# Performance work log

Hardware: AMD Instinct MI355X
Metric: run time of the kernel (lower is better)

The kernel has to match this reference:

```python
"""One inference step of a 4-layer hybrid streaming encoder trunk (chunk-causal, CHUNK = 64 frames).

Each layer (weights per layer, nothing shared across layers):
  x += 1/2 * SwiGLU_1(RMSNorm(x))                               (macaron half-step FFN)
  h  = RMSNorm(x); one combined projection h @ w_in -> columns for three head groups:
     A: chunk-windowed GQA (8 q heads / 2 kv heads, window 128 = 2 whole chunks back + own chunk),
        QK-norm, partial rotary (first 32 of 128 dims, theta 5e5), learned per-head attention sinks
     B: chunked attention (4 heads) over own chunk + previous 8 chunks, QK-norm,
        learned relative-position bias indexed by clipped distance (per head)
     M: cross-attention (4 heads) into 256 memory tokens (keys/values from RMSNorm(mem) @ w_mem_kv), QK-norm
  x += concat(A, B, M) @ w_out
  x += 1/2 * SwiGLU_2(RMSNorm(x))                               (macaron half-step FFN)

Inputs:
  x_prompt (BATCH, SEQ, D_MODEL), x_sample (DEC_BATCH, DEC_SEQ, D_MODEL)
  cache_a_k, cache_a_v   (DEPTH, DEC_BATCH, min(WINDOW, PAST_LEN), H_A_KV, HEAD_DIM)
  cache_b_k, cache_b_v   (DEPTH, DEC_BATCH, min(BAND_ROWS, PAST_LEN), H_B, HEAD_DIM)
  cache_mem_k, cache_mem_v (DEPTH, DEC_BATCH, N_MEM, H_M, HEAD_DIM)
  mem_prompt (BATCH, N_MEM, D_MODEL), then weights stacked over DEPTH.
Output tuple:
  y_prompt (BATCH, SEQ, D_MODEL), y_sample (DEC_BATCH, DEC_SEQ, D_MODEL),
  new_a_k_prompt, new_a_v_prompt     (DEPTH, BATCH, min(WINDOW, SEQ), H_A_KV, HEAD_DIM)
  new_b_k_prompt, new_b_v_prompt     (DEPTH, BATCH, min(BAND_ROWS, SEQ), H_B, HEAD_DIM)
  new_mem_k_prompt, new_mem_v_prompt (DEPTH, BATCH, N_MEM, H_M, HEAD_DIM)
  new_a_k_sample, new_a_v_sample     (DEPTH, DEC_BATCH, DEC_SEQ, H_A_KV, HEAD_DIM)
  new_b_k_sample, new_b_v_sample     (DEPTH, DEC_BATCH, DEC_SEQ, H_B, HEAD_DIM)
"""
import jax, jax.numpy as jnp
from jax import lax

D_MODEL = 2048
BATCH = 8
SEQ = 4096
DEPTH = 4
DEC_BATCH = 8
DEC_SEQ = 32
PAST_LEN = 1024

CHUNK = 64
HEAD_DIM = 128
H_A = 8
H_A_KV = 2
WINDOW = 128
WIN_CHUNKS = WINDOW // CHUNK
H_B = 4
BAND_CHUNKS = 8
BAND_ROWS = BAND_CHUNKS * CHUNK
REL_CLIP = 128
H_M = 4
N_MEM = 256
MIX_WIDTH = (H_A + H_B + H_M) * HEAD_DIM
IN_COLS = (H_A + 2 * H_A_KV + 3 * H_B + H_M) * HEAD_DIM
ROT_DIM = HEAD_DIM // 4
ROPE_THETA = 500000.0
D_FF = ((8 * D_MODEL // 3 + 127) // 128) * 128
EPS = 1e-6


def rms_norm(x, g):
    xf = x.astype(jnp.float32)
    y = xf * lax.rsqrt(jnp.mean(xf * xf, axis=-1, keepdims=True) + EPS)
    return (y * g.astype(jnp.float32)).astype(x.dtype)


def swiglu(h, w_i, w_o):
    gate, up = jnp.split(h @ w_i, 2, axis=-1)
    return (jax.nn.silu(gate) * up) @ w_o


def rope_partial(x, pos):
    half = ROT_DIM // 2
    inv_freq = ROPE_THETA ** (-jnp.arange(half, dtype=jnp.float32) / half)
    ang = pos.astype(jnp.float32)[:, None] * inv_freq[None, :]
    cos = jnp.cos(ang)[None, :, None, :]
    sin = jnp.sin(ang)[None, :, None, :]
    xf = x.astype(jnp.float32)
    x1, x2, rest = xf[..., :half], xf[..., half:ROT_DIM], xf[..., ROT_DIM:]
    out = jnp.concatenate([x1 * cos - x2 * sin, x2 * cos + x1 * sin, rest], axis=-1)
    return out.astype(x.dtype)


def rel_bias_matrix(table):
    band = BAND_ROWS + CHUNK
    i = jnp.arange(CHUNK)[:, None]
    j = jnp.arange(band)[None, :]
    dist = BAND_ROWS + i - j
    idx = jnp.clip(dist, -REL_CLIP, REL_CLIP) + REL_CLIP
    return table[:, idx].astype(jnp.float32)[:, None]


def chunk_band_attention(q, k, v, k_past, v_past, n_past_chunks, sinks, bias):
    '''Chunk-causal band attention: every query of chunk c reads all valid keys of chunks
    c - n_past_chunks .. c. q (b, t, hq, d); k, v (b, t, hk, d); k_past, v_past (b, lp, hk, d)
    are the newest lp <= n_past_chunks*CHUNK earlier rows (lp = 0 for a new stream).
    sinks: (hq,) learned sink logits or None; bias: (hk, g, CHUNK, band) or None.'''
    b, t, hq, d = q.shape
    hk = k.shape[2]
    g = hq // hk
    p_rows = n_past_chunks * CHUNK
    lp = k_past.shape[1]
    n_chunks = -(-t // CHUNK)
    tp = n_chunks * CHUNK
    band = p_rows + CHUNK

    def pad_rows(x_past, x_new):
        zl = jnp.zeros((b, p_rows - lp, hk, d), x_new.dtype)
        zr = jnp.zeros((b, tp - t, hk, d), x_new.dtype)
        return jnp.concatenate([zl, x_past.astype(x_new.dtype), x_new, zr], axis=1)

    kk = pad_rows(k_past, k)
    vv = pad_rows(v_past, v)
    idx = jnp.arange(p_rows + tp)
    valid = (idx >= p_rows - lp) & (idx < p_rows + t)
    qq = jnp.pad(q, ((0, 0), (0, tp - t), (0, 0), (0, 0))).reshape(b, n_chunks, CHUNK, hk, g, d)
    qq = jnp.moveaxis(qq, 1, 0)
    scale = d ** -0.5
    if sinks is not None:
        sink = sinks.astype(jnp.float32).reshape(hk, g)[None, :, :, None, None]

    def one_chunk(args):
        c, qb = args
        start = c * CHUNK
        kb = lax.dynamic_slice_in_dim(kk, start, band, axis=1)
        vb = lax.dynamic_slice_in_dim(vv, start, band, axis=1)
        mb = lax.dynamic_slice_in_dim(valid, start, band)
        s = jnp.einsum('bqhgd,bkhd->bhgqk', qb.astype(jnp.float32), kb.astype(jnp.float32)) * scale
        if bias is not None:
            s = s + bias[None]
        s = jnp.where(mb[None, None, None, None, :], s, -jnp.inf)
        if sinks is not None:
            m = jnp.maximum(jnp.max(s, axis=-1, keepdims=True), sink)
            e = jnp.exp(s - m)
            p = e / (jnp.sum(e, axis=-1, keepdims=True) + jnp.exp(sink - m))
        else:
            p = jax.nn.softmax(s, axis=-1)
        return jnp.einsum('bhgqk,bkhd->bqhgd', p.astype(vb.dtype), vb)

    out = lax.map(one_chunk, (jnp.arange(n_chunks), qq))
    out = jnp.moveaxis(out, 0, 1).reshape(b, tp, hq, d)
    return out[:, :t]


def memory_kv(mem, g_norm, w_kv, g_k):
    b, n, _ = mem.shape
    m = rms_norm(mem, g_norm) @ w_kv
    mk, mv = jnp.split(m, 2, axis=-1)
    mk = rms_norm(mk.reshape(b, n, H_M, HEAD_DIM), g_k)
    return mk, mv.reshape(b, n, H_M, HEAD_DIM)


def memory_attention(q, mk, mv):
    s = jnp.einsum('bqhd,bmhd->bhqm', q.astype(jnp.float32), mk.astype(jnp.float32)) * (HEAD_DIM ** -0.5)
    p = jax.nn.softmax(s, axis=-1)
    return jnp.einsum('bhqm,bmhd->bqhd', p.astype(mv.dtype), mv.astype(q.dtype))


def trunk_layer(x, pos, a_k_past, a_v_past, b_k_past, b_v_past, mem_k, mem_v, lw):
    (g_ff1, w1i, w1o, g_mix, w_in_l, qk_g, sinks, rel_tab, w_out_l, g_ff2, w2i, w2o) = lw
    b, t, _ = x.shape
    x = x + 0.5 * swiglu(rms_norm(x, g_ff1), w1i, w1o)
    h = rms_norm(x, g_mix)
    proj = h @ w_in_l
    sizes = (H_A * HEAD_DIM, H_A_KV * HEAD_DIM, H_A_KV * HEAD_DIM,
             H_B * HEAD_DIM, H_B * HEAD_DIM, H_B * HEAD_DIM)
    points = []
    acc = 0
    for s_ in sizes:
        acc += s_
        points.append(acc)
    qa, ka, va, qb, kb, vb, qm = jnp.split(proj, points, axis=-1)

    def heads(z, n):
        return z.reshape(b, t, n, HEAD_DIM)

    qa = rope_partial(rms_norm(heads(qa, H_A), qk_g[0]), pos)
    ka = rope_partial(rms_norm(heads(ka, H_A_KV), qk_g[1]), pos)
    va = heads(va, H_A_KV)
    qb = rms_norm(heads(qb, H_B), qk_g[2])
    kb = rms_norm(heads(kb, H_B), qk_g[3])
    vb = heads(vb, H_B)
    qm = rms_norm(heads(qm, H_M), qk_g[4])

    o_a = chunk_band_attention(qa, ka, va, a_k_past, a_v_past, WIN_CHUNKS, sinks, None)
    o_b = chunk_band_attention(qb, kb, vb, b_k_past, b_v_past, BAND_CHUNKS, None, rel_bias_matrix(rel_tab))
    o_m = memory_attention(qm, mem_k, mem_v)
    o = jnp.concatenate([o_a.reshape(b, t, -1), o_b.reshape(b, t, -1), o_m.reshape(b, t, -1)], axis=-1)
    x = x + o @ w_out_l
    x = x + 0.5 * swiglu(rms_norm(x, g_ff2), w2i, w2o)
    return x, ka, va, kb, vb


def setup_inputs(seed: int = 0) -> dict:
    key = jax.random.key(seed)
    ks = jax.random.split(key, 32)
    f32 = jnp.float32
    la = min(WINDOW, PAST_LEN)
    lb = min(BAND_ROWS, PAST_LEN)

    def nrm(k, shape, scale=1.0):
        return jax.random.normal(k, shape, f32) * scale

    def gain(k, shape):
        return 1.0 + 0.05 * jax.random.normal(k, shape, f32)

    return {
        'x_prompt': nrm(ks[0], (BATCH, SEQ, D_MODEL)),
        'x_sample': nrm(ks[1], (DEC_BATCH, DEC_SEQ, D_MODEL)),
        'cache_a_k': nrm(ks[2], (DEPTH, DEC_BATCH, la, H_A_KV, HEAD_DIM)),
        'cache_a_v': nrm(ks[3], (DEPTH, DEC_BATCH, la, H_A_KV, HEAD_DIM)),
        'cache_b_k': nrm(ks[4], (DEPTH, DEC_BATCH, lb, H_B, HEAD_DIM)),
        'cache_b_v': nrm(ks[5], (DEPTH, DEC_BATCH, lb, H_B, HEAD_DIM)),
        'cache_mem_k': nrm(ks[6], (DEPTH, DEC_BATCH, N_MEM, H_M, HEAD_DIM)),
        'cache_mem_v': nrm(ks[7], (DEPTH, DEC_BATCH, N_MEM, H_M, HEAD_DIM)),
        'mem_prompt': nrm(ks[8], (BATCH, N_MEM, D_MODEL)),
        'norm_ff1': gain(ks[9], (DEPTH, D_MODEL)),
        'w_ff1_in': nrm(ks[10], (DEPTH, D_MODEL, 2 * D_FF), D_MODEL ** -0.5),
        'w_ff1_out': nrm(ks[11], (DEPTH, D_FF, D_MODEL), D_FF ** -0.5),
        'norm_mix': gain(ks[12], (DEPTH, D_MODEL)),
        'w_in': nrm(ks[13], (DEPTH, D_MODEL, IN_COLS), D_MODEL ** -0.5),
        'qk_gain': gain(ks[14], (DEPTH, 6, HEAD_DIM)),
        'attn_sinks': nrm(ks[15], (DEPTH, H_A), 0.5),
        'rel_bias': nrm(ks[16], (DEPTH, H_B, 2 * REL_CLIP + 1), 0.1),
        'norm_mem': gain(ks[17], (DEPTH, D_MODEL)),
        'w_mem_kv': nrm(ks[18], (DEPTH, D_MODEL, 2 * H_M * HEAD_DIM), D_MODEL ** -0.5),
        'w_out': nrm(ks[19], (DEPTH, MIX_WIDTH, D_MODEL), MIX_WIDTH ** -0.5),
        'norm_ff2': gain(ks[20], (DEPTH, D_MODEL)),
        'w_ff2_in': nrm(ks[21], (DEPTH, D_MODEL, 2 * D_FF), D_MODEL ** -0.5),
        'w_ff2_out': nrm(ks[22], (DEPTH, D_FF, D_MODEL), D_FF ** -0.5),
    }


def reference(x_prompt, x_sample, cache_a_k, cache_a_v, cache_b_k, cache_b_v, cache_mem_k, cache_mem_v,
              mem_prompt, norm_ff1, w_ff1_in, w_ff1_out, norm_mix, w_in, qk_gain, attn_sinks, rel_bias,
              norm_mem, w_mem_kv, w_out, norm_ff2, w_ff2_in, w_ff2_out):
    b_p, t_p, _ = x_prompt.shape
    t_s = x_sample.shape[1]
    pos_p = jnp.arange(t_p, dtype=jnp.int32)
    pos_s = PAST_LEN + jnp.arange(t_s, dtype=jnp.int32)
    keep_a = min(WINDOW, t_p)
    keep_b = min(BAND_ROWS, t_p)
    empty_a = jnp.zeros((b_p, 0, H_A_KV, HEAD_DIM), x_prompt.dtype)
    empty_b = jnp.zeros((b_p, 0, H_B, HEAD_DIM), x_prompt.dtype)
    xp, xs = x_prompt, x_sample
    ak_p, av_p, bk_p, bv_p, mk_p, mv_p = [], [], [], [], [], []
    ak_s, av_s, bk_s, bv_s = [], [], [], []
    for l in range(DEPTH):
        lw = (norm_ff1[l], w_ff1_in[l], w_ff1_out[l], norm_mix[l], w_in[l], qk_gain[l], attn_sinks[l],
              rel_bias[l], w_out[l], norm_ff2[l], w_ff2_in[l], w_ff2_out[l])
        mk, mv = memory_kv(mem_prompt, norm_mem[l], w_mem_kv[l], qk_gain[l, 5])
        xp, ka, va, kb, vb = trunk_layer(xp, pos_p, empty_a, empty_a, empty_b, empty_b, mk, mv, lw)
        ak_p.append(ka[:, t_p - keep_a:])
        av_p.append(va[:, t_p - keep_a:])
        bk_p.append(kb[:, t_p - keep_b:])
        bv_p.append(vb[:, t_p - keep_b:])
        mk_p.append(mk)
        mv_p.append(mv)
        xs, ka, va, kb, vb = trunk_layer(xs, pos_s, cache_a_k[l], cache_a_v[l], cache_b_k[l], cache_b_v[l],
                                         cache_mem_k[l], cache_mem_v[l], lw)
        ak_s.append(ka)
        av_s.append(va)
        bk_s.append(kb)
        bv_s.append(vb)
    return (xp, xs,
            jnp.stack(ak_p), jnp.stack(av_p), jnp.stack(bk_p), jnp.stack(bv_p),
            jnp.stack(mk_p), jnp.stack(mv_p),
            jnp.stack(ak_s), jnp.stack(av_s), jnp.stack(bk_s), jnp.stack(bv_s))
```

## Files before the change

kernel.hip:

```cpp
#include <hip/hip_runtime.h>
#include <cstdio>
#include <cstdint>

__device__ __forceinline__ int lane_id_opaque() { int l; asm volatile("v_mbcnt_lo_u32_b32 %0, -1, 0\n\tv_mbcnt_hi_u32_b32 %0, -1, %0" : "=v"(l)); return l; }
template <int M> __device__ __forceinline__ float swz_xor(float v) { return __int_as_float(__builtin_amdgcn_ds_swizzle(__float_as_int(v), (M << 10) | 0x1f)); }

namespace pg8 {
#define PG8_LAS __attribute__((address_space(3)))
typedef unsigned short bf16_t;
typedef short bf16x8 __attribute__((ext_vector_type(8)));
typedef float f32x4 __attribute__((ext_vector_type(4)));
typedef unsigned u32x4 __attribute__((ext_vector_type(4)));
constexpr int BM = 256, BK = 64, HALF = 128, HTB = HALF * BK * 2  , STAGE_BYTES = 8 * HTB, NXCD = 8, WGM = 8;

__host__ __device__ __forceinline__ int lds_byte(int r, int c) { const int st = (r >> 4) * 2 + (c >> 5), rr = r & 15, cc = c & 31, ob = rr * 64 + cc * 2; return st * 1024 + (ob ^ (((ob >> 9) & 1) << 5)); }
__host__ __device__ __forceinline__ void stage_rc(int b, int& R, int& C) { const int st = b / 1024, sb = b % 1024, swz = sb ^ (((sb >> 9) & 1) << 5); R = (st >> 1) * 16 + swz / 64; C = (st & 1) * 32 + (swz % 64) / 2; }
__host__ __device__ __forceinline__ int perm32(int rho) { const int n = rho >> 4, i = rho & 15; return 8 * (i >> 2) + 4 * n + (i & 3); }

struct Unit { int pm, pn; };
struct Gemm { const bf16_t* A; const bf16_t* Bt; int M, N, K; };

struct StaticOrder {
    int nM, nN, nwg, G, c;
    __host__ __device__ void init(int M, int N, int G_, int c_) { nM = M / BM; nN = N / BM; nwg = nM * nN; G = G_; c = c_; }
    __host__ __device__ bool next(int i, Unit& u) const {
        const long L = (long)i * G + c; if (L >= nwg) return false;
        int wgid = (int)L; { const int q = nwg / NXCD, r = nwg % NXCD, xcd = wgid % NXCD, off = wgid / NXCD; wgid = (xcd < r ? xcd * (q + 1) : r * (q + 1) + (xcd - r) * q) + off; }
        const int nig = WGM * nN, gid = wgid / nig, fm = gid * WGM, gsz = (nM - fm) < WGM ? (nM - fm) : WGM;
        u.pm = fm + ((wgid % nig) % gsz); u.pn = (wgid % nig) / gsz; return true;
    }
    __device__ __forceinline__ void a_ready(const Unit&) const {}
    __device__ __forceinline__ void done(const Unit&) const {}
};

__device__ __forceinline__ unsigned cvt_pk_bf16(float lo, float hi) { unsigned r; asm volatile("v_cvt_pk_bf16_f32 %0, %1, %2" : "=v"(r) : "v"(lo), "v"(hi)); return r; }

template <class Epi, class Sched, bool ALIGN_EPI = false, bool SP2 = false>
__device__ __forceinline__ void gemm_phase(PG8_LAS unsigned char* lds, const Gemm g, const Sched& S, const Epi& E, const int wid) {
    const int lane = lane_id_opaque();
    const int tid = wid * 64 + lane, wr = wid >> 2, wc = wid & 3, fr = lane & 15, fq = lane >> 4;
    const int K = g.K, nt = K / BK;
    unsigned voffA[2], voffB[2];
#pragma unroll
    for (int i = 0; i < 2; ++i) { int R, C; stage_rc(tid * 16 + i * 8192, R, C); const int Rb = Epi::PERM ? ((R & ~31) + perm32(R & 31)) : R;
        voffA[i] = (unsigned)(R * K + C) * 2u; voffB[i] = (unsigned)(Rb * K + C) * 2u; }
    const size_t kstep = (size_t)(BK * 2);
    const size_t hstep = (size_t)HALF * K * 2;
    const size_t tstep = 2 * hstep;
    const unsigned ldsw = (unsigned)wid * 1024u;
    const int aoff = lds_byte(wr * 64 + fr, fq * 8), boff = lds_byte(wc * 32 + fr, fq * 8);
#define PG8_SA(b, h) (((b) * 2 + (h)) * HTB)
#define PG8_SB(b, h) ((4 + (b) * 2 + (h)) * HTB)
#define PG8_STAGE(bufoff, gbase, voff) do { _Pragma("unroll") for (int _i = 0; _i < 2; ++_i) \
        __builtin_amdgcn_global_load_lds((const unsigned*)((const char*)(gbase) + (voff)[_i]), (PG8_LAS unsigned*)(lds + (bufoff) + ldsw + _i * 8192), 16, 0, 0); } while (0)
#define PG8_LDA(dst, b, h) do { _Pragma("unroll") for (int m = 0; m < 4; ++m) _Pragma("unroll") for (int k = 0; k < 2; ++k) dst[m][k] = *(const PG8_LAS bf16x8*)(lds + PG8_SA(b, h) + aoff + m * 2048 + k * 1024); } while (0)
#define PG8_LDB(dst, b, h) do { _Pragma("unroll") for (int n = 0; n < 2; ++n) _Pragma("unroll") for (int k = 0; k < 2; ++k) dst[n][k] = *(const PG8_LAS bf16x8*)(lds + PG8_SB(b, h) + boff + n * 2048 + k * 1024); } while (0)
#define PG8_MMA(ai, bj, At, Bt) do { __builtin_amdgcn_s_setprio(1); _Pragma("unroll") for (int m = 0; m < 4; ++m) _Pragma("unroll") for (int n = 0; n < 2; ++n) _Pragma("unroll") for (int k = 0; k < 2; ++k) \
        acc[ai][bj][m][n] = __builtin_amdgcn_mfma_f32_16x16x32_bf16(Bt[n][k], At[m][k], acc[ai][bj][m][n], 0, 0, 0); __builtin_amdgcn_s_setprio(0); } while (0)
#define PG8_WAIT_V(n) asm volatile("s_waitcnt vmcnt(" #n ")" ::: "memory")
#define PG8_WAIT_L(n) asm volatile("s_waitcnt lgkmcnt(" #n ")" ::: "memory")
#define PG8_BAR __builtin_amdgcn_s_barrier()
#define PG8_SCHED __builtin_amdgcn_sched_barrier(0)
    Unit cur, nxt; int ui = 0;
    if (!S.next(0, cur)) return;
    f32x4 acc[2][2][4][2];
#pragma unroll
    for (int a = 0; a < 2; ++a)
#pragma unroll
        for (int b = 0; b < 2; ++b)
#pragma unroll
            for (int m = 0; m < 4; ++m)
#pragma unroll
                for (int n = 0; n < 2; ++n) acc[a][b][m][n] = (f32x4){0.f, 0.f, 0.f, 0.f};
    bf16x8 At[4][2], B0[2][2], B1[2][2];
    const char* cA = (const char*)g.A + (size_t)cur.pm * tstep; const char* cB = (const char*)g.Bt + (size_t)cur.pn * tstep;
    S.a_ready(cur);
    if constexpr (SP2) {
        PG8_STAGE(PG8_SB(0, 0), cB, voffB); PG8_STAGE(PG8_SB(0, 1), cB + hstep, voffB); PG8_STAGE(PG8_SA(0, 0), cA, voffA); PG8_STAGE(PG8_SA(0, 1), cA + hstep, voffA);
        if (wr == 1) PG8_BAR;
        PG8_WAIT_V(2); PG8_BAR;
        PG8_STAGE(PG8_SB(1, 0), cB + kstep, voffB); PG8_STAGE(PG8_SA(1, 0), cA + kstep, voffA); PG8_STAGE(PG8_SB(1, 1), cB + hstep + kstep, voffB);
        PG8_WAIT_V(6); PG8_BAR;
    } else {
        PG8_STAGE(PG8_SB(0, 0), cB, voffB); PG8_STAGE(PG8_SA(0, 0), cA, voffA); PG8_STAGE(PG8_SB(0, 1), cB + hstep, voffB); PG8_STAGE(PG8_SA(0, 1), cA + hstep, voffA);
        if (wr == 1) PG8_BAR;
        PG8_WAIT_V(4); PG8_BAR;
        PG8_STAGE(PG8_SB(1, 0), cB + kstep, voffB); PG8_STAGE(PG8_SA(1, 0), cA + kstep, voffA); PG8_STAGE(PG8_SB(1, 1), cB + hstep + kstep, voffB);
        PG8_WAIT_V(6); PG8_BAR;
    }
    for (;;) {
        const bool has_next = S.next(ui + 1, nxt);
        const char* nA = has_next ? (const char*)g.A + (size_t)nxt.pm * tstep : cA; const char* nB = has_next ? (const char*)g.Bt + (size_t)nxt.pn * tstep : cB;
        for (int t = 0; t < nt; t += 2) {
            const bool last = (t == nt - 2);
            const char* a1 = cA + (size_t)(t + 1) * kstep;
            const char* a2 = last ? nA : cA + (size_t)(t + 2) * kstep; const char* b2 = last ? nB : cB + (size_t)(t + 2) * kstep;
            const char* a3 = a2 + kstep; const char* b3 = b2 + kstep;
            if (last && has_next) S.a_ready(nxt);
            if constexpr (SP2) {
            PG8_LDB(B0, 0, 0); PG8_LDB(B1, 0, 1); PG8_SCHED; PG8_LDA(At, 0, 0); PG8_STAGE(PG8_SA(1, 1), a1 + hstep, voffA);
            PG8_WAIT_V(8); PG8_WAIT_L(0); PG8_BAR; PG8_MMA(0, 0, At, B0); PG8_MMA(0, 1, At, B1); PG8_BAR; PG8_SCHED;
            PG8_LDA(At, 0, 1); PG8_STAGE(PG8_SB(0, 0), b2, voffB); PG8_STAGE(PG8_SB(0, 1), b2 + hstep, voffB); PG8_STAGE(PG8_SA(0, 0), a2, voffA);
            PG8_WAIT_V(8); PG8_WAIT_L(0); PG8_BAR; PG8_MMA(1, 0, At, B0); PG8_MMA(1, 1, At, B1); PG8_BAR; PG8_SCHED;
            PG8_LDB(B0, 1, 0); PG8_LDB(B1, 1, 1); PG8_SCHED; PG8_LDA(At, 1, 0); PG8_STAGE(PG8_SA(0, 1), a2 + hstep, voffA);
            PG8_WAIT_V(8); PG8_WAIT_L(0); PG8_BAR; PG8_MMA(0, 0, At, B0); PG8_MMA(0, 1, At, B1); PG8_BAR; PG8_SCHED;
            PG8_LDA(At, 1, 1); PG8_STAGE(PG8_SB(1, 0), b3, voffB); PG8_STAGE(PG8_SB(1, 1), b3 + hstep, voffB); PG8_STAGE(PG8_SA(1, 0), a3, voffA);
            PG8_WAIT_V(8); PG8_WAIT_L(0); PG8_BAR; PG8_MMA(1, 0, At, B0); PG8_MMA(1, 1, At, B1); PG8_BAR; PG8_SCHED;
            } else {
            PG8_LDB(B0, 0, 0); PG8_SCHED; PG8_LDA(At, 0, 0); PG8_STAGE(PG8_SA(1, 1), a1 + hstep, voffA);
            PG8_WAIT_L(8); PG8_BAR; PG8_WAIT_L(0); PG8_MMA(0, 0, At, B0); PG8_BAR; PG8_SCHED;
            PG8_LDB(B1, 0, 1); PG8_STAGE(PG8_SB(0, 0), b2, voffB);
            PG8_BAR; PG8_WAIT_L(0); PG8_MMA(0, 1, At, B1); PG8_BAR;
            PG8_LDA(At, 0, 1); PG8_STAGE(PG8_SA(0, 0), a2, voffA);
            PG8_BAR; PG8_WAIT_L(0); PG8_MMA(1, 0, At, B0); PG8_BAR; PG8_SCHED;
            PG8_STAGE(PG8_SB(0, 1), b2 + hstep, voffB);
            PG8_WAIT_V(6); PG8_BAR; PG8_MMA(1, 1, At, B1); PG8_BAR;
            PG8_LDB(B0, 1, 0); PG8_SCHED; PG8_LDA(At, 1, 0); PG8_STAGE(PG8_SA(0, 1), a2 + hstep, voffA);
            PG8_WAIT_L(8); PG8_BAR; PG8_WAIT_L(0); PG8_MMA(0, 0, At, B0); PG8_BAR; PG8_SCHED;
            PG8_LDB(B1, 1, 1); PG8_STAGE(PG8_SB(1, 0), b3, voffB);
            PG8_BAR; PG8_WAIT_L(0); PG8_MMA(0, 1, At, B1); PG8_BAR;
            PG8_LDA(At, 1, 1); PG8_STAGE(PG8_SA(1, 0), a3, voffA);
            PG8_BAR; PG8_WAIT_L(0); PG8_MMA(1, 0, At, B0); PG8_BAR; PG8_SCHED;
            PG8_STAGE(PG8_SB(1, 1), b3 + hstep, voffB);
            PG8_WAIT_V(6); PG8_BAR; PG8_MMA(1, 1, At, B1); PG8_BAR;
            }
        }
        if constexpr (ALIGN_EPI) { if (wr == 0) PG8_BAR; }
        E(acc, cur, wr, wc, fr, fq); S.done(cur);
        if (!has_next) break;
#pragma unroll
        for (int a = 0; a < 2; ++a)
#pragma unroll
            for (int b = 0; b < 2; ++b)
#pragma unroll
                for (int m = 0; m < 4; ++m)
#pragma unroll
                    for (int n = 0; n < 2; ++n) acc[a][b][m][n] = (f32x4){0.f, 0.f, 0.f, 0.f};
        cur = nxt; cA = nA; cB = nB; ++ui;
        if constexpr (ALIGN_EPI) { if (wr == 1) PG8_BAR; }
    }
    PG8_WAIT_V(0);
    if constexpr (!ALIGN_EPI) { if (wr == 0) PG8_BAR; }
    PG8_BAR;
#undef PG8_SA
#undef PG8_SB
#undef PG8_STAGE
#undef PG8_LDA
#undef PG8_LDB
#undef PG8_MMA
#undef PG8_WAIT_V
#undef PG8_WAIT_L
#undef PG8_BAR
#undef PG8_SCHED
}
}

constexpr int DM = 2048, NBATCH = 8, SEQ = 4096, DEPTH = 4, SBATCH = 8, SSEQ = 32, PAST = 1024;
constexpr int HD = 128, NMEM = 256;
constexpr int INC = 3584, DFF = 5504, MIXW = 2048;
constexpr int MP = NBATCH * SEQ, MS = SBATCH * SSEQ, MT = MP + MS;
constexpr int MMEM = NBATCH * NMEM;
constexpr int C_QA = 0, C_KA = 1024, C_VA = 1280, C_QB = 1536, C_KB = 2048, C_VB = 2560, C_QM = 3072;
constexpr float EPS = 1e-6f;
constexpr float LOG2E = 1.4426950408889634f;

constexpr size_t O_YP = 0;
constexpr size_t O_YS = O_YP + (size_t)MP * DM;
constexpr size_t O_AKP = O_YS + (size_t)MS * DM;
constexpr size_t O_AVP = O_AKP + (size_t)DEPTH * NBATCH * 128 * 2 * HD;
constexpr size_t O_BKP = O_AVP + (size_t)DEPTH * NBATCH * 128 * 2 * HD;
constexpr size_t O_BVP = O_BKP + (size_t)DEPTH * NBATCH * 512 * 4 * HD;
constexpr size_t O_MKP = O_BVP + (size_t)DEPTH * NBATCH * 512 * 4 * HD;
constexpr size_t O_MVP = O_MKP + (size_t)DEPTH * NBATCH * NMEM * 4 * HD;
constexpr size_t O_AKS = O_MVP + (size_t)DEPTH * NBATCH * NMEM * 4 * HD;
constexpr size_t O_AVS = O_AKS + (size_t)DEPTH * SBATCH * SSEQ * 2 * HD;
constexpr size_t O_BKS = O_AVS + (size_t)DEPTH * SBATCH * SSEQ * 2 * HD;
constexpr size_t O_BVS = O_BKS + (size_t)DEPTH * SBATCH * SSEQ * 4 * HD;
constexpr size_t O_END = O_BVS + (size_t)DEPTH * SBATCH * SSEQ * 4 * HD;
static_assert(O_END == 96468992, "output size");

constexpr size_t MiB = 1u << 20;
constexpr size_t WS_CTL = 0, CTL_ZERO_BYTES = 1 * MiB;
constexpr size_t SZ_W1A = (size_t)2 * DFF * DM * 2, SZ_W1B = (size_t)DM * DFF * 2, SZ_WIN = (size_t)INC * DM * 2, SZ_WOUT = (size_t)DM * MIXW * 2;
constexpr size_t LW_W1A = 0, LW_W1B = LW_W1A + SZ_W1A, LW_WIN = LW_W1B + SZ_W1B, LW_WOUT = LW_WIN + SZ_WIN, LW_W2A = LW_WOUT + SZ_WOUT, LW_W2B = LW_W2A + SZ_W1A, LW_END = LW_W2B + SZ_W1B;
constexpr size_t WS_W = 2 * MiB;
constexpr size_t WS_WMEM = WS_W + DEPTH * LW_END;
constexpr size_t WS_H = WS_WMEM + (size_t)DEPTH * 1024 * DM * 2;
constexpr size_t WS_AMEM = WS_H + (size_t)MT * DM * 2;
constexpr size_t WS_MKB = WS_AMEM + (size_t)MMEM * DM * 2;
constexpr size_t WS_MVB = WS_MKB + (size_t)DEPTH * MMEM * 512 * 2;
constexpr size_t WS_CAK = WS_MVB + (size_t)DEPTH * MMEM * 512 * 2;
constexpr size_t N_CA = (size_t)DEPTH * SBATCH * 128 * 2 * HD, N_CB = (size_t)DEPTH * SBATCH * 512 * 4 * HD, N_CM = (size_t)DEPTH * SBATCH * NMEM * 4 * HD;
constexpr size_t WS_CAV = WS_CAK + N_CA * 2, WS_CBK = WS_CAV + N_CA * 2, WS_CBV = WS_CBK + N_CB * 2, WS_CMK = WS_CBV + N_CB * 2, WS_CMV = WS_CMK + N_CM * 2;
constexpr size_t WS_HID = WS_CMV + N_CM * 2;
constexpr size_t WS_PROJ = WS_HID, WS_OB = WS_PROJ + (size_t)MT * INC * 2;
constexpr size_t SZ_HID = (size_t)MT * DFF * 2, SZ_PO = (size_t)MT * INC * 2 + (size_t)MT * DM * 2;
constexpr size_t WS_END = WS_HID + (SZ_HID > SZ_PO ? SZ_HID : SZ_PO);
static_assert(WS_END < (size_t)1400 * MiB, "workspace budget");
static_assert(WS_W % 256 == 0 && LW_END % 256 == 0 && WS_H % 256 == 0 && WS_HID % 256 == 0 && WS_OB % 256 == 0, "alignment");

constexpr int CW_BAR = 4096;
constexpr int RING_BYTES = 131072, LDSCTL_OFF = RING_BYTES, MISC_OFF = LDSCTL_OFF + 320, LDS_BYTES = 147456;
constexpr int NWAVES = 8;

#define GAS __attribute__((address_space(1)))
#define LAS __attribute__((address_space(3)))
typedef unsigned short bf16;
typedef unsigned v4u __attribute__((ext_vector_type(4)));
typedef float f32x4 __attribute__((ext_vector_type(4)));
typedef short bf16x8 __attribute__((ext_vector_type(8)));
#define LDS_WAIT() asm volatile("s_waitcnt lgkmcnt(0)" ::: "memory")
#define VM_WAIT() asm volatile("s_waitcnt vmcnt(0)" ::: "memory")
__device__ __forceinline__ unsigned pk2(float lo, float hi) { return pg8::cvt_pk_bf16(lo, hi); }
__device__ __forceinline__ float bf_lo(unsigned w) { return __uint_as_float(w << 16); }
__device__ __forceinline__ float bf_hi(unsigned w) { return __uint_as_float(w & 0xffff0000u); }

#define XB_TMO      128
#define XB_XCNT(j)  (256  + 64 * (j))
#define XB_XSUB(j)  (1280 + 64 * (j))
#define XB_XGEN(j)  (2304 + 64 * (j))
#define XB_TOP      3328
#define XB_TOPGEN   3392
#define XCD_BAR_WORDS 3456
#define XB_SPIN_CAP (1u << 18)
__device__ __forceinline__ unsigned xb_ld(unsigned* p)              { return __hip_atomic_load(p, __ATOMIC_RELAXED, __HIP_MEMORY_SCOPE_AGENT); }
__device__ __forceinline__ unsigned xb_add(unsigned* p, unsigned v) { return __hip_atomic_fetch_add(p, v, __ATOMIC_RELAXED, __HIP_MEMORY_SCOPE_AGENT); }
__device__ __forceinline__ unsigned xb_xcc_id() { return (unsigned)__builtin_amdgcn_s_getreg((3 << 11) | 20) & 0xFu; }
#define XB_SPIN(cond, bar) do { unsigned _sp = 0; while (cond) { __builtin_amdgcn_s_sleep(1); \
    if ((++_sp & 255u) == 0u) { if (xb_ld(&(bar)[XB_TMO])) break; if (_sp > XB_SPIN_CAP) { atomicAdd(&(bar)[XB_TMO], 1u); break; } } } } while (0)
struct XcdBarrier { unsigned* bar; unsigned x; volatile LAS unsigned* st; };
__device__ __forceinline__ XcdBarrier xcd_barrier_post(unsigned* bar, volatile LAS unsigned* st) {
    XcdBarrier b; b.bar = bar; b.x = xb_xcc_id(); b.st = st;
    if (threadIdx.x == 0) (void)xb_add(&bar[XB_XCNT(b.x)], 1u);
    return b;
}
__device__ __forceinline__ void xcd_barrier_complete(unsigned* bar, unsigned x, unsigned& nloc, unsigned& nx) {
    const unsigned G = gridDim.x * gridDim.y * gridDim.z;
    unsigned sum, cnt, mine, sp = 0u;
    for (;;) {
        sum = 0u; cnt = 0u; mine = 0u;
#pragma unroll
        for (unsigned j = 0; j < 16; ++j) { const unsigned c = xb_ld(&bar[XB_XCNT(j)]); sum += c; cnt += (c > 0u) ? 1u : 0u; mine = (j == x) ? c : mine; }
        if (sum == G) break;
        __builtin_amdgcn_s_sleep(1);
        if ((++sp & 255u) == 0u) { if (xb_ld(&bar[XB_TMO])) break; if (sp > XB_SPIN_CAP) { atomicAdd(&bar[XB_TMO], 1u); break; } }
    }
    nloc = mine > 0u ? mine : 1u; nx = cnt > 0u ? cnt : 1u;
}
__device__ __forceinline__ void xcd_barrier(const XcdBarrier& b) {
    asm volatile("s_waitcnt vmcnt(0)" ::: "memory");
    __syncthreads();
    if (threadIdx.x == 0) {
        unsigned* bar = b.bar;
        __builtin_amdgcn_s_waitcnt(0);
        unsigned nloc = b.st[0], nx = b.st[1];
        if (nloc == 0u) { xcd_barrier_complete(bar, b.x, nloc, nx); b.st[0] = nloc; b.st[1] = nx; }
        const unsigned old = xb_add(&bar[XB_XSUB(b.x)], 1u);
        const unsigned gen = old / nloc;
        if (old + 1u == (gen + 1u) * nloc) {
            __builtin_amdgcn_fence(__ATOMIC_RELEASE, "agent");
            asm volatile("s_waitcnt vmcnt(0)" ::: "memory");
            const unsigned og = xb_add(&bar[XB_TOP], 1u);
            const unsigned tg = og / nx;
            if (og + 1u == (tg + 1u) * nx) xb_add(&bar[XB_TOPGEN], 1u);
            else XB_SPIN(xb_ld(&bar[XB_TOPGEN]) == tg, bar);
            __builtin_amdgcn_fence(__ATOMIC_ACQUIRE, "agent");
            xb_add(&bar[XB_XGEN(b.x)], 1u);
            asm volatile("s_waitcnt vmcnt(0)" ::: "memory");
        } else {
            XB_SPIN(xb_ld(&bar[XB_XGEN(b.x)]) == gen, bar);
            __builtin_amdgcn_fence(__ATOMIC_ACQUIRE, "agent");
            asm volatile("s_waitcnt vmcnt(0)" ::: "memory");
        }
    }
    __syncthreads();
}

struct EpiSwiGLU {
    static constexpr bool PERM = true, AFTER_DRAIN = false;
    bf16* O;
    __device__ __forceinline__ void operator()(const pg8::f32x4 (&acc)[2][2][4][2], const pg8::Unit& u, int wr, int wc, int fr, int fq) const {
        const int row0 = u.pm * 256 + wr * 64 + fr, col0 = u.pn * 128 + wc * 32 + 8 * fq;
#pragma unroll
        for (int ai = 0; ai < 2; ++ai)
#pragma unroll
            for (int m = 0; m < 4; ++m) {
                bf16* rowp = O + (size_t)(row0 + ai * 128 + m * 16) * DFF + col0;
                float h[8];
#pragma unroll
                for (int n = 0; n < 2; ++n)
#pragma unroll
                    for (int j = 0; j < 4; ++j) { const float g = acc[ai][0][m][n][j], up = acc[ai][1][m][n][j];
                        const float e = __builtin_amdgcn_exp2f(-g * LOG2E); h[n * 4 + j] = g * __builtin_amdgcn_rcpf(1.0f + e) * up; }
                v4u w; w.x = pk2(h[0], h[1]); w.y = pk2(h[2], h[3]); w.z = pk2(h[4], h[5]); w.w = pk2(h[6], h[7]);
                *(v4u*)rowp = w; }
    }
};
struct EpiResid {
    static constexpr bool PERM = false, AFTER_DRAIN = false;
    const float* resP; const float* resS; float* dst; float scale;
    __device__ __forceinline__ void operator()(const pg8::f32x4 (&acc)[2][2][4][2], const pg8::Unit& u, int wr, int wc, int fr, int fq) const {
        const int rloc = wr * 64 + fr, col0 = u.pn * 256 + wc * 32 + 4 * fq;
        const float* rb = (u.pm < MP / 256) ? resP + (size_t)u.pm * 256 * DM : resS;
        float* db = dst + (size_t)u.pm * 256 * DM;
#pragma unroll
        for (int ai = 0; ai < 2; ++ai)
#pragma unroll
            for (int m = 0; m < 4; ++m) { const size_t off = (size_t)(rloc + ai * 128 + m * 16) * DM + col0;
#pragma unroll
                for (int bj = 0; bj < 2; ++bj)
#pragma unroll
                    for (int n = 0; n < 2; ++n) { const f32x4 r = *(const f32x4*)(rb + off + bj * 128 + n * 16); *(f32x4*)(db + off + bj * 128 + n * 16) = r + acc[ai][bj][m][n] * scale; }
                asm volatile("" ::: "memory"); }
    }
};
struct EpiProj {
    static constexpr bool PERM = true, AFTER_DRAIN = false;
    bf16* O;
    __device__ __forceinline__ void operator()(const pg8::f32x4 (&acc)[2][2][4][2], const pg8::Unit& u, int wr, int wc, int fr, int fq) const {
        const int row0 = u.pm * 256 + wr * 64 + fr, col0 = u.pn * 256 + wc * 32 + 8 * fq;
#pragma unroll
        for (int ai = 0; ai < 2; ++ai)
#pragma unroll
            for (int m = 0; m < 4; ++m) { bf16* rowp = O + (size_t)(row0 + ai * 128 + m * 16) * INC + col0;
#pragma unroll
                for (int bj = 0; bj < 2; ++bj) { const f32x4 v0 = acc[ai][bj][m][0], v1 = acc[ai][bj][m][1];
                    v4u w; w.x = pk2(v0[0], v0[1]); w.y = pk2(v0[2], v0[3]); w.z = pk2(v1[0], v1[1]); w.w = pk2(v1[2], v1[3]);
                    *(v4u*)(rowp + bj * 128) = w; } }
    }
};
struct EpiMem {
    static constexpr bool PERM = false, AFTER_DRAIN = false;
    float* outK;
    __device__ __forceinline__ void operator()(const pg8::f32x4 (&acc)[2][2][4][2], const pg8::Unit& u, int wr, int wc, int fr, int fq) const {
        const int l = u.pn >> 2, part = (u.pn >> 1) & 1, half = u.pn & 1;
        float* base = outK + (size_t)part * (O_MVP - O_MKP) + (size_t)l * MMEM * 512 + (size_t)u.pm * 256 * 512;
        const int rloc = wr * 64 + fr, col0 = half * 256 + wc * 32 + 4 * fq;
#pragma unroll
        for (int ai = 0; ai < 2; ++ai)
#pragma unroll
            for (int m = 0; m < 4; ++m) { float* rowp = base + (size_t)(rloc + ai * 128 + m * 16) * 512 + col0;
#pragma unroll
                for (int bj = 0; bj < 2; ++bj)
#pragma unroll
                    for (int n = 0; n < 2; ++n) *(f32x4*)(rowp + bj * 128 + n * 16) = acc[ai][bj][m][n]; }
    }
};

__device__ __forceinline__ float wave_sum(float v) {
    v += swz_xor<1>(v); v += swz_xor<2>(v); v += swz_xor<4>(v); v += swz_xor<8>(v); v += swz_xor<16>(v);
    auto rr = __builtin_amdgcn_permlane32_swap(__float_as_uint(v), __float_as_uint(v), false, false);
    return __uint_as_float(rr[0]) + __uint_as_float(rr[1]);
}
__device__ __forceinline__ float sum16(float v) {
    v += swz_xor<1>(v); v += swz_xor<2>(v); v += swz_xor<4>(v); v += swz_xor<8>(v); return v;
}
__device__ __forceinline__ void tr_item(const float* W, int N, int K, bf16* WT, int k0, int nsrc0, int ndst0, const float* gs, LAS float* scr, int lane) {
#pragma unroll 8
    for (int i = 0; i < 32; ++i) { const int kk = 2 * i + (lane >> 5); float v = W[(size_t)(k0 + kk) * N + nsrc0 + (lane & 31)]; if (gs) v *= gs[k0 + kk]; scr[kk * 33 + (lane & 31)] = v; }
    LDS_WAIT(); asm volatile("" ::: "memory");
    const int c = lane & 7;
#pragma unroll
    for (int j = 0; j < 4; ++j) { const int n = (lane >> 3) + 8 * j; const LAS float* s = scr + (8 * c) * 33 + n;
        v4u o; o.x = pk2(s[0 * 33], s[1 * 33]); o.y = pk2(s[2 * 33], s[3 * 33]); o.z = pk2(s[4 * 33], s[5 * 33]); o.w = pk2(s[6 * 33], s[7 * 33]);
        *(GAS v4u*)(WT + (size_t)(ndst0 + n) * K + k0 + 8 * c) = o; }
    LDS_WAIT(); asm volatile("" ::: "memory");
}
__device__ __forceinline__ void rms_row_to_bf16(const float* xrow, const float* g, bf16* orow, int lane) {
    const GAS f32x4* xr = (const GAS f32x4*)xrow + lane;
    f32x4 v[8]; float s = 0.f;
#pragma unroll
    for (int j = 0; j < 8; ++j) { v[j] = xr[64 * j]; s += (v[j].x * v[j].x + v[j].y * v[j].y) + (v[j].z * v[j].z + v[j].w * v[j].w); }
    const float rstd = 1.0f / sqrtf(wave_sum(s) * (1.f / DM) + EPS);
    GAS unsigned long long* o8 = (GAS unsigned long long*)orow + lane;
#pragma unroll
    for (int j = 0; j < 8; ++j) { f32x4 gg = (f32x4){1.f, 1.f, 1.f, 1.f}; if (g) gg = ((const GAS f32x4*)g)[lane + 64 * j];
        o8[64 * j] = (unsigned long long)pk2(v[j].x * rstd * gg.x, v[j].y * rstd * gg.y) | ((unsigned long long)pk2(v[j].z * rstd * gg.z, v[j].w * rstd * gg.w) << 32); }
}

__constant__ double ROPE_REV[16] = {0.15915494309189535, 0.0700865215877985, 0.03086376340470123, 0.013591370636193905, 0.005985185712713705, 0.002635675898667414,
    0.001160663641240061, 0.0005111175045375439, 0.00022507907903927653, 9.911730936901935e-05, 4.364795279280289e-05, 1.9221100684944863e-05,
    8.464330808241401e-06, 3.727408601915352e-06, 1.6414262627950345e-06, 7.228293068832865e-07};

namespace att {
typedef short s16x4 __attribute__((ext_vector_type(4)));
typedef float f32x16 __attribute__((ext_vector_type(16)));
typedef unsigned u32x4 __attribute__((ext_vector_type(4)));
#define KSWZ(row, colB) ((row) * 256 + ((colB) ^ (((row) & 7) << 4)))
__device__ __forceinline__ int crow(int r, int hi) { return (r & 3) + 8 * (r >> 2) + 4 * hi; }
__device__ __forceinline__ int v_st(int k, int c) { const int kk = (k & ~0xC) | ((k & 4) << 1) | ((k & 8) >> 1); return ((kk >> 3) * 4 + (c >> 5)) * 512 + ((kk & 7) * 32 + (c & 31)) * 2; }
__device__ __forceinline__ int v_rd_base(int lane) { return ((lane & 3) << 3) | (((lane >> 2) & 3) << 6) | (((lane >> 4) & 1) << 5) | (((lane >> 5) & 1) << 8); }
constexpr int v_rd_off(int d0, int ks, int half) { return d0 * 512 + ks * 4096 + half * 2048; }
template <int OFF> __device__ __forceinline__ s16x4 tr_read(int vb) {
    s16x4 r; asm volatile("ds_read_b64_tr_b16 %0, %1 offset:%2" : "=&v"(r) : "v"(vb), "i"(OFF) : "memory"); return r;
}
template <int D0> __device__ __forceinline__ void pv_one(f32x16& od, int vb, bf16x8 pa0, bf16x8 pa1, bf16x8 pa2, bf16x8 pa3) {
    const s16x4 l0 = tr_read<v_rd_off(D0, 0, 0)>(vb), h0 = tr_read<v_rd_off(D0, 0, 1)>(vb), l1 = tr_read<v_rd_off(D0, 1, 0)>(vb), h1 = tr_read<v_rd_off(D0, 1, 1)>(vb);
    const s16x4 l2 = tr_read<v_rd_off(D0, 2, 0)>(vb), h2 = tr_read<v_rd_off(D0, 2, 1)>(vb), l3 = tr_read<v_rd_off(D0, 3, 0)>(vb), h3 = tr_read<v_rd_off(D0, 3, 1)>(vb);
    asm volatile("s_waitcnt lgkmcnt(0)" ::: "memory"); __builtin_amdgcn_sched_barrier(0);
#define PKV(L, H) (bf16x8){L[0], L[1], L[2], L[3], H[0], H[1], H[2], H[3]}
    od = __builtin_amdgcn_mfma_f32_32x32x16_bf16(pa0, PKV(l0, h0), od, 0, 0, 0);
    od = __builtin_amdgcn_mfma_f32_32x32x16_bf16(pa1, PKV(l1, h1), od, 0, 0, 0);
    od = __builtin_amdgcn_mfma_f32_32x32x16_bf16(pa2, PKV(l2, h2), od, 0, 0, 0);
    od = __builtin_amdgcn_mfma_f32_32x32x16_bf16(pa3, PKV(l3, h3), od, 0, 0, 0);
#undef PKV
}
struct Params {
    const bf16* q; bf16* o; int ldq; int active;
    const bf16 *k0, *v0; int ld0, n0;
    const bf16 *k1, *v1; int ld1, nv1;
    int ntile, tlo, thi;
    float m0, l0;
    int bias, tboff, i0;
};
__device__ __forceinline__ void unit(LAS unsigned char* lds, const Params& P, LAS float* tab, const float* tabsrc, const int wid) {
    const int lane = lane_id_opaque();
    const int tid = wid * 64 + lane, r32 = lane & 31, hi = lane >> 5;
    if (tabsrc != nullptr && tid < 257) tab[tid] = tabsrc[tid] * LOG2E;
    LAS float* wsf = (LAS float*)(lds + 65536 + wid * 256); LAS float* li_l = wsf; LAS float* al_l = wsf + 32;
    const int ldsbase = (int)(unsigned)(uintptr_t)lds;
    bf16x8 qr[8];
    if (P.active) {
        const bf16* Qw = P.q + (size_t)r32 * P.ldq + hi * 8;
#pragma unroll
        for (int d0 = 0; d0 < 8; ++d0) qr[d0] = *(const bf16x8*)(Qw + d0 * 16);
    } else {
#pragma unroll
        for (int d0 = 0; d0 < 8; ++d0) qr[d0] = (bf16x8){0, 0, 0, 0, 0, 0, 0, 0};
    }
    float m_reg = P.m0, l_reg = P.l0;
    f32x16 o[4];
#pragma unroll
    for (int d = 0; d < 4; ++d)
#pragma unroll
        for (int r = 0; r < 16; ++r) o[d][r] = 0.f;
    const int sr = tid >> 4, sc = (tid & 15) * 8;
    const int vst0 = v_st(sr, sc), vst1 = v_st(32 + sr, sc), kst0 = KSWZ(sr, sc * 2), kst1 = KSWZ(32 + sr, sc * 2);
    bf16x8 ks0, ks1, vs0, vs1;
    const bf16x8 zero8 = (bf16x8){0, 0, 0, 0, 0, 0, 0, 0};
#define ATT_LOAD(t) do { const bool s0 = (t) < P.n0; const bf16* kp = s0 ? P.k0 + (size_t)(t) * 64 * P.ld0 : P.k1; const bf16* vp = s0 ? P.v0 + (size_t)(t) * 64 * P.ld0 : P.v1; \
        const int ld = s0 ? P.ld0 : P.ld1, nv = s0 ? 64 : P.nv1; \
        ks0 = zero8; ks1 = zero8; vs0 = zero8; vs1 = zero8; \
        if (sr < nv) { ks0 = *(const bf16x8*)(kp + (size_t)sr * ld + sc); vs0 = *(const bf16x8*)(vp + (size_t)sr * ld + sc); } \
        if (32 + sr < nv) { ks1 = *(const bf16x8*)(kp + (size_t)(32 + sr) * ld + sc); vs1 = *(const bf16x8*)(vp + (size_t)(32 + sr) * ld + sc); } } while (0)
    const int NT = P.ntile;
    ATT_LOAD(0);
    for (int t = 0; t < NT; ++t) {
        const int buf = t & 1;
        asm volatile("s_waitcnt vmcnt(0)" ::: "memory");
        LAS unsigned char* Kb = lds + buf * 16384; LAS unsigned char* Vb = lds + 32768 + buf * 16384;
        *(LAS bf16x8*)(Kb + kst0) = ks0; *(LAS bf16x8*)(Kb + kst1) = ks1; *(LAS bf16x8*)(Vb + vst0) = vs0; *(LAS bf16x8*)(Vb + vst1) = vs1;
        if (t + 1 < NT) ATT_LOAD(t + 1);
        __syncthreads();
        if (P.active && t >= P.tlo && t <= P.thi) {
            f32x16 p0, p1;
#pragma unroll
            for (int r = 0; r < 16; ++r) { p0[r] = 0.f; p1[r] = 0.f; }
#pragma unroll
            for (int d0 = 0; d0 < 8; ++d0) { const int cb = (d0 * 16 + hi * 8) * 2;
                const bf16x8 b0 = *(const LAS bf16x8*)(Kb + KSWZ(r32, cb)); const bf16x8 b1 = *(const LAS bf16x8*)(Kb + KSWZ(32 + r32, cb));
                p0 = __builtin_amdgcn_mfma_f32_32x32x16_bf16(b0, qr[d0], p0, 0, 0, 0);
                p1 = __builtin_amdgcn_mfma_f32_32x32x16_bf16(b1, qr[d0], p1, 0, 0, 0); }
            constexpr float C = 0.088388347648318440f * LOG2E;
            if (P.bias) {
                const int tb = t - P.tboff;
                if (tb <= 5) { const float bc = tab[256];
#pragma unroll
                    for (int r = 0; r < 16; ++r) { p0[r] = fmaf(p0[r], C, bc); p1[r] = fmaf(p1[r], C, bc); } }
                else { const int base = 512 - 64 * tb + P.i0 + r32 + 128;
#pragma unroll
                    for (int r = 0; r < 16; ++r) { const int kk = crow(r, hi); int i0x = base - kk, i1x = base - kk - 32; i0x = i0x > 256 ? 256 : i0x; i1x = i1x > 256 ? 256 : i1x;
                        p0[r] = fmaf(p0[r], C, tab[i0x]); p1[r] = fmaf(p1[r], C, tab[i1x]); } }
            } else {
#pragma unroll
                for (int r = 0; r < 16; ++r) { p0[r] *= C; p1[r] *= C; }
            }
            const int nv = (t < P.n0) ? 64 : P.nv1;
            if (nv < 64) {
#pragma unroll
                for (int r = 0; r < 16; ++r) { const int kk = crow(r, hi); if (kk >= nv) p0[r] = -1e30f; if (kk + 32 >= nv) p1[r] = -1e30f; }
            }
            float pmax = p0[0];
#pragma unroll
            for (int r = 1; r < 16; ++r) pmax = fmaxf(pmax, p0[r]);
#pragma unroll
            for (int r = 0; r < 16; ++r) pmax = fmaxf(pmax, p1[r]);
            { auto rr = __builtin_amdgcn_permlane32_swap(__float_as_uint(pmax), __float_as_uint(pmax), false, false);
              pmax = fmaxf(__uint_as_float(rr[0]), __uint_as_float(rr[1])); }
            const float mn = fmaxf(m_reg, pmax); const float alpha = __builtin_amdgcn_exp2f(m_reg - mn); m_reg = mn;
            float ps = 0.f;
#pragma unroll
            for (int r = 0; r < 16; ++r) { p0[r] = __builtin_amdgcn_exp2f(p0[r] - mn); p1[r] = __builtin_amdgcn_exp2f(p1[r] - mn); ps += p0[r] + p1[r]; }
            { auto rr = __builtin_amdgcn_permlane32_swap(__float_as_uint(ps), __float_as_uint(ps), false, false);
              ps = __uint_as_float(rr[0]) + __uint_as_float(rr[1]); }
            l_reg = l_reg * alpha + ps;
            if (__any(alpha < 1.f)) { if (hi == 0) al_l[r32] = alpha; asm volatile("s_waitcnt lgkmcnt(0)" ::: "memory");
#pragma unroll
                for (int r = 0; r < 16; ++r) { const float a = al_l[crow(r, hi)];
#pragma unroll
                    for (int d = 0; d < 4; ++d) o[d][r] *= a; } }
            bf16x8 pa0, pa1, pa2, pa3;
#define PK4(P_, BASE, OUT) do { unsigned a0 = pk2(P_[BASE + 0], P_[BASE + 1]), a1 = pk2(P_[BASE + 2], P_[BASE + 3]);   \
    unsigned b0 = pk2(P_[BASE + 4], P_[BASE + 5]), b1 = pk2(P_[BASE + 6], P_[BASE + 7]);                              \
    auto r0 = __builtin_amdgcn_permlane32_swap(a0, b0, false, false); auto r1 = __builtin_amdgcn_permlane32_swap(a1, b1, false, false); \
    u32x4 w = {r0[0], r1[0], r0[1], r1[1]}; OUT = __builtin_bit_cast(bf16x8, w); } while (0)
            PK4(p0, 0, pa0); PK4(p0, 8, pa1); PK4(p1, 0, pa2); PK4(p1, 8, pa3);
#undef PK4
            const int vb = ldsbase + 32768 + buf * 16384 + v_rd_base(lane);
            pv_one<0>(o[0], vb, pa0, pa1, pa2, pa3); pv_one<1>(o[1], vb, pa0, pa1, pa2, pa3); pv_one<2>(o[2], vb, pa0, pa1, pa2, pa3); pv_one<3>(o[3], vb, pa0, pa1, pa2, pa3);
        }
    }
#undef ATT_LOAD
    if (P.active) {
        if (hi == 0) li_l[r32] = l_reg; asm volatile("s_waitcnt lgkmcnt(0)" ::: "memory");
#pragma unroll
        for (int r = 0; r < 16; ++r) { const int orow = crow(r, hi); const float rl = __builtin_amdgcn_rcpf(li_l[orow]);
            bf16* op = P.o + (size_t)orow * MIXW + r32;
#pragma unroll
            for (int d0 = 0; d0 < 4; ++d0) op[d0 * 32] = (bf16)(pk2(o[d0][r] * rl, 0.f) & 0xffffu); }
    }
    __syncthreads();
}
}

struct Args { const float* in[23]; float* out; unsigned char* ws; };
enum { I_XP = 0, I_XS, I_CAK, I_CAV, I_CBK, I_CBV, I_CMK, I_CMV, I_MEM, I_NFF1, I_WFF1I, I_WFF1O, I_NMIX, I_WIN, I_QKG, I_SINK, I_REL, I_NMEM, I_WMEM, I_WOUT, I_NFF2, I_WFF2I, I_WFF2O };

#define CAS __attribute__((address_space(4)))
__global__ void __launch_bounds__(NWAVES * 64, 2) enc_fwd(Args args) {
    extern __shared__ __attribute__((aligned(16))) unsigned char lds_raw[];
    LAS unsigned char* lds = (LAS unsigned char*)lds_raw;
    volatile LAS unsigned* MISC = (volatile LAS unsigned*)(lds + MISC_OFF);
    const int G0 = gridDim.x, bx0 = blockIdx.x, wave0 = __builtin_amdgcn_readfirstlane((int)threadIdx.x >> 6);
    unsigned char* const ws0 = args.ws; float* const out0 = args.out;
    const float* const CAS* const ain0 = (const float* const CAS*)__builtin_amdgcn_kernarg_segment_ptr();
#define PHASE_IDS() \
    const int lane = lane_id_opaque(); \
    int G = G0, bx = bx0, wave = wave0; unsigned long long ws_i = (unsigned long long)ws0, out_i = (unsigned long long)out0; const float* const CAS* ain = ain0; \
    asm volatile("" : "+s"(G), "+s"(bx), "+s"(wave), "+s"(ws_i), "+s"(out_i), "+s"(ain)); \
    unsigned char* const ws = (unsigned char*)(GAS unsigned char*)ws_i; float* const out = (float*)(GAS float*)out_i;     \
    const int tid = wave * 64 + lane, vcu = (G % 8 == 0) ? (bx % 8) * (G / 8) + bx / 8 : bx, NGW = G * NWAVES, gw = vcu * NWAVES + wave; \
    (void)tid; (void)gw; (void)NGW; (void)out; (void)ain; (void)ws
#define WSP(off) ((bf16*)(ws + (off)))
#define AIN(i) ((const float*)(const GAS float*)ain[i])
    for (int u = threadIdx.x; u < (LDS_BYTES - LDSCTL_OFF) / 4; u += NWAVES * 64) ((LAS unsigned*)(lds + LDSCTL_OFF))[u] = 0u;
    __syncthreads();
    XcdBarrier bar = xcd_barrier_post((unsigned*)(ws0 + WS_CTL) + CW_BAR, MISC + 8);
#define GRID_BAR() xcd_barrier(bar)

    {
        PHASE_IDS();
        LAS float* scr = (LAS float*)(lds + wave * 16384);
        constexpr int IT_A = (DM / 64) * (2 * DFF / 32), IT_B = (DFF / 64) * (DM / 32), IT_IN = (DM / 64) * (INC / 32), IT_OUT = (MIXW / 64) * (DM / 32), IT_MEM = (DM / 64) * (1024 / 32);
        constexpr int IT_L = 2 * IT_A + 2 * IT_B + IT_IN + IT_OUT + IT_MEM;
        for (int it = gw; it < DEPTH * IT_L; it += NGW) {
            const int l = it / IT_L; int r = it % IT_L;
            unsigned char* lw = ws + WS_W + (size_t)l * LW_END;
            if (r < 2 * IT_A) {
                const int f = r / IT_A; r -= f * IT_A;
                const float* W = (f ? AIN(I_WFF2I) : AIN(I_WFF1I)) + (size_t)l * DM * 2 * DFF; bf16* WT = (bf16*)(lw + (f ? LW_W2A : LW_W1A));
                const int nblk = 2 * DFF / 32, kb = r / nblk, nb = r % nblk, nd = nb * 32;
                const int ns = ((nd & 255) >> 7) * DFF + (nd >> 8) * 128 + (nd & 127);
                tr_item(W, 2 * DFF, DM, WT, kb * 64, ns, nd, nullptr, scr, lane); continue; }
            r -= 2 * IT_A;
            if (r < 2 * IT_B) {
                const int f = r / IT_B; r -= f * IT_B;
                const float* W = (f ? AIN(I_WFF2O) : AIN(I_WFF1O)) + (size_t)l * DFF * DM; bf16* WT = (bf16*)(lw + (f ? LW_W2B : LW_W1B));
                const int nblk = DM / 32, kb = r / nblk, nb = r % nblk;
                tr_item(W, DM, DFF, WT, kb * 64, nb * 32, nb * 32, nullptr, scr, lane); continue; }
            r -= 2 * IT_B;
            if (r < IT_IN) { const float* W = AIN(I_WIN) + (size_t)l * DM * INC; bf16* WT = (bf16*)(lw + LW_WIN);
                const int nblk = INC / 32, kb = r / nblk, nb = r % nblk;
                tr_item(W, INC, DM, WT, kb * 64, nb * 32, nb * 32, nullptr, scr, lane); continue; }
            r -= IT_IN;
            if (r < IT_OUT) { const float* W = AIN(I_WOUT) + (size_t)l * MIXW * DM; bf16* WT = (bf16*)(lw + LW_WOUT);
                const int nblk = DM / 32, kb = r / nblk, nb = r % nblk;
                tr_item(W, DM, MIXW, WT, kb * 64, nb * 32, nb * 32, nullptr, scr, lane); continue; }
            r -= IT_OUT;
            { const float* W = AIN(I_WMEM) + (size_t)l * DM * 1024; bf16* WT = WSP(WS_WMEM) + (size_t)l * 1024 * DM;
                const int nblk = 1024 / 32, kb = r / nblk, nb = r % nblk;
                tr_item(W, 1024, DM, WT, kb * 64, nb * 32, nb * 32, AIN(I_NMEM) + (size_t)l * DM, scr, lane); }
        }
        {
            const size_t gt = (size_t)gw * 64 + lane, GT = (size_t)NGW * 64;
#define CVT_CACHE(IDX, NEL, OFF) do { const float* src = AIN(IDX); bf16* dst = WSP(OFF); \
                for (size_t i = gt; i < (NEL) / 8; i += GT) { const f32x4 a = *(const GAS f32x4*)(src + i * 8), b = *(const GAS f32x4*)(src + i * 8 + 4); \
                    v4u w; w.x = pk2(a.x, a.y); w.y = pk2(a.z, a.w); w.z = pk2(b.x, b.y); w.w = pk2(b.z, b.w); *(GAS v4u*)(dst + i * 8) = w; } } while (0)
            CVT_CACHE(I_CAK, N_CA, WS_CAK); CVT_CACHE(I_CAV, N_CA, WS_CAV); CVT_CACHE(I_CBK, N_CB, WS_CBK); CVT_CACHE(I_CBV, N_CB, WS_CBV); CVT_CACHE(I_CMK, N_CM, WS_CMK); CVT_CACHE(I_CMV, N_CM, WS_CMV);
#undef CVT_CACHE
        }
        for (int m = gw; m < MMEM; m += NGW) rms_row_to_bf16(AIN(I_MEM) + (size_t)m * DM, nullptr, WSP(WS_AMEM) + (size_t)m * DM, lane);
        for (int m = gw; m < MT; m += NGW) { const float* xr = (m < MP) ? AIN(I_XP) + (size_t)m * DM : AIN(I_XS) + (size_t)(m - MP) * DM;
            rms_row_to_bf16(xr, AIN(I_NFF1), WSP(WS_H) + (size_t)m * DM, lane); }
    }
    GRID_BAR();
    {
        PHASE_IDS();
        pg8::Gemm g{WSP(WS_AMEM), WSP(WS_WMEM), MMEM, DEPTH * 1024, DM}; pg8::StaticOrder S; S.init(MMEM, DEPTH * 1024, G, bx);
        EpiMem E{out + O_MKP};
        pg8::gemm_phase<EpiMem, pg8::StaticOrder, true, true>(lds, g, S, E, wave);
    }
    GRID_BAR();
    { PHASE_IDS();
    for (int it = gw; it < DEPTH * MMEM; it += NGW) {
        const int l = it / MMEM; const size_t off = (size_t)it * 512 + lane * 8;
        const float* gk = AIN(I_QKG) + ((size_t)l * 6 + 5) * HD + (lane & 15) * 8;
        float* kp = out + O_MKP + off; const float* vp = out + O_MVP + off;
        f32x4 a = *(const GAS f32x4*)kp, b = *(const GAS f32x4*)(kp + 4);
        float ss = (a.x * a.x + a.y * a.y) + (a.z * a.z + a.w * a.w) + (b.x * b.x + b.y * b.y) + (b.z * b.z + b.w * b.w);
        const float rstd = 1.0f / sqrtf(sum16(ss) * (1.f / HD) + EPS);
        const f32x4 g0 = *(const GAS f32x4*)gk, g1 = *(const GAS f32x4*)(gk + 4);
        a = a * rstd * g0; b = b * rstd * g1;
        *(GAS f32x4*)kp = a; *(GAS f32x4*)(kp + 4) = b;
        v4u w; w.x = pk2(a.x, a.y); w.y = pk2(a.z, a.w); w.z = pk2(b.x, b.y); w.w = pk2(b.z, b.w); *(GAS v4u*)(WSP(WS_MKB) + off) = w;
        const f32x4 c = *(const GAS f32x4*)vp, d = *(const GAS f32x4*)(vp + 4);
        w.x = pk2(c.x, c.y); w.y = pk2(c.z, c.w); w.z = pk2(d.x, d.y); w.w = pk2(d.z, d.w); *(GAS v4u*)(WSP(WS_MVB) + off) = w;
    } }

    for (int l = 0; l < DEPTH; ++l) {
        {
            PHASE_IDS();
            pg8::Gemm g{WSP(WS_H), WSP(WS_W + (size_t)l * LW_END + LW_W1A), MT, 2 * DFF, DM}; pg8::StaticOrder S; S.init(MT, 2 * DFF, G, bx);
            EpiSwiGLU E{WSP(WS_HID)};
            pg8::gemm_phase<EpiSwiGLU, pg8::StaticOrder, true, true>(lds, g, S, E, wave);
        }
        GRID_BAR();
        {
            PHASE_IDS();
            pg8::Gemm g{WSP(WS_HID), WSP(WS_W + (size_t)l * LW_END + LW_W1B), MT, DM, DFF}; pg8::StaticOrder S; S.init(MT, DM, G, bx);
            EpiResid E{l == 0 ? AIN(I_XP) : out + O_YP, l == 0 ? AIN(I_XS) : out + O_YS, out, 0.5f};
            pg8::gemm_phase<EpiResid, pg8::StaticOrder, true, true>(lds, g, S, E, wave);
        }
        GRID_BAR();
        { PHASE_IDS(); for (int m = gw; m < MT; m += NGW) rms_row_to_bf16(out + (size_t)m * DM, AIN(I_NMIX) + (size_t)l * DM, WSP(WS_H) + (size_t)m * DM, lane); }
        GRID_BAR();
        {
            PHASE_IDS();
            pg8::Gemm g{WSP(WS_H), WSP(WS_W + (size_t)l * LW_END + LW_WIN), MT, INC, DM}; pg8::StaticOrder S; S.init(MT, INC, G, bx);
            EpiProj E{WSP(WS_PROJ)};
            pg8::gemm_phase<EpiProj, pg8::StaticOrder, true, true>(lds, g, S, E, wave);
        }
        GRID_BAR();
        {
            PHASE_IDS();
            bf16* PROJ = WSP(WS_PROJ);
            const int li = lane & 15, grp = lane >> 4;
            const float* qkg = AIN(I_QKG) + (size_t)l * 6 * HD + li * 8;
            for (int row = gw; row < MT; row += NGW) {
                bf16* pr = PROJ + (size_t)row * INC;
                int b, t, pos; const bool isP = row < MP;
                if (isP) { b = row >> 12; t = row & 4095; pos = t; } else { const int s = row - MP; b = s >> 5; t = s & 31; pos = PAST + t; }
                float cs[8], sn[8];
#pragma unroll
                for (int j = 0; j < 8; ++j) { const double rev = (double)pos * ROPE_REV[8 * (li & 1) + j]; const float fr = (float)(rev - floor(rev));
                    cs[j] = __builtin_amdgcn_cosf(fr); sn[j] = __builtin_amdgcn_sinf(fr); }
#pragma unroll
                for (int s = 0; s < 7; ++s) {
                    const v4u raw = *(const GAS v4u*)(pr + s * 512 + lane * 8);
                    float x[8] = {bf_lo(raw.x), bf_hi(raw.x), bf_lo(raw.y), bf_hi(raw.y), bf_lo(raw.z), bf_hi(raw.z), bf_lo(raw.w), bf_hi(raw.w)};
                    const bool isv = (s == 5) || (s == 2 && grp >= 2);
                    const int gi = (s < 2) ? 0 : (s == 2) ? 1 : (s == 3) ? 2 : (s == 4) ? 3 : 4;
                    const bool rope = (s < 2) || (s == 2 && grp < 2);
                    if (s != 5) {
                        float ss = 0.f;
#pragma unroll
                        for (int j = 0; j < 8; ++j) ss += x[j] * x[j];
                        const float rstd = 1.0f / sqrtf(sum16(ss) * (1.f / HD) + EPS);
                        const f32x4 g0 = *(const GAS f32x4*)(qkg + gi * HD), g1 = *(const GAS f32x4*)(qkg + gi * HD + 4);
                        const float gg[8] = {g0.x, g0.y, g0.z, g0.w, g1.x, g1.y, g1.z, g1.w};
                        float y[8];
#pragma unroll
                        for (int j = 0; j < 8; ++j) y[j] = x[j] * rstd * gg[j];
                        if (s <= 2) {
#pragma unroll
                            for (int j = 0; j < 8; ++j) { const float oth = swz_xor<2>(y[j]);
                                const float rot = (li < 2) ? (y[j] * cs[j] - oth * sn[j]) : (y[j] * cs[j] + oth * sn[j]);
                                if (rope && li < 4) y[j] = rot; }
                        }
#pragma unroll
                        for (int j = 0; j < 8; ++j) x[j] = isv ? x[j] : y[j];
                        v4u w; w.x = pk2(x[0], x[1]); w.y = pk2(x[2], x[3]); w.z = pk2(x[4], x[5]); w.w = pk2(x[6], x[7]);
                        if (!isv) *(GAS v4u*)(pr + s * 512 + lane * 8) = w;
                    }
                    if (s == 2 || s == 4 || s == 5) {
                        float* dst = nullptr;
                        if (s == 2) { const int gh = grp & 1; const bool v = grp >= 2;
                            if (isP) { if (t >= SEQ - 128) dst = out + (v ? O_AVP : O_AKP) + ((((size_t)l * NBATCH + b) * 128 + (t - (SEQ - 128))) * 2 + gh) * HD; }
                            else dst = out + (v ? O_AVS : O_AKS) + ((((size_t)l * SBATCH + b) * SSEQ + t) * 2 + gh) * HD;
                        } else { const bool v = (s == 5);
                            if (isP) { if (t >= SEQ - 512) dst = out + (v ? O_BVP : O_BKP) + ((((size_t)l * NBATCH + b) * 512 + (t - (SEQ - 512))) * 4 + grp) * HD; }
                            else dst = out + (v ? O_BVS : O_BKS) + ((((size_t)l * SBATCH + b) * SSEQ + t) * 4 + grp) * HD;
                        }
                        if (dst) { dst += li * 8; *(GAS f32x4*)dst = (f32x4){x[0], x[1], x[2], x[3]}; *(GAS f32x4*)(dst + 4) = (f32x4){x[4], x[5], x[6], x[7]}; }
                    }
                }
            }
        }
        GRID_BAR();
        {
            PHASE_IDS();
            LAS float* tab = (LAS float*)(lds + 69632);
            bf16* PROJ = WSP(WS_PROJ); bf16* OB = WSP(WS_OB);
            constexpr int NUNITS = 512 + 512 + 1024 + 32 + 32 + 16;
            for (int u = bx; u < NUNITS; u += G) {
                att::Params P; P.ldq = INC; P.active = 1; P.k1 = nullptr; P.v1 = nullptr; P.ld1 = INC; P.nv1 = 64; P.m0 = -1e30f; P.l0 = 0.f; P.bias = 0; P.tboff = 0; P.i0 = 0;
                int bias_h = -1;
                if (u < 512) {
                    const int b = u >> 6, h = (u >> 4) & 3, c0 = (u & 15) * 4, cw = c0 + (wave >> 1), i0 = (wave & 1) * 32;
                    const size_t rowq = (size_t)b * SEQ + cw * 64 + i0;
                    P.q = PROJ + rowq * INC + C_QB + h * HD; P.o = OB + rowq * MIXW + (8 + h) * HD;
                    const int cfirst = c0 - 8 > 0 ? c0 - 8 : 0; P.ntile = c0 + 4 - cfirst; P.n0 = P.ntile;
                    P.k0 = PROJ + ((size_t)b * SEQ + cfirst * 64) * INC + C_KB + h * HD; P.v0 = PROJ + ((size_t)b * SEQ + cfirst * 64) * INC + C_VB + h * HD; P.ld0 = INC;
                    P.tboff = cw - 8 - cfirst; P.tlo = P.tboff > 0 ? P.tboff : 0; P.thi = cw - cfirst; P.bias = 1; P.i0 = i0; bias_h = h;
                } else if (u < 1024) {
                    const int v = u - 512, b = v >> 6, h = (v >> 4) & 3, qb = v & 15;
                    const size_t rowq = (size_t)b * SEQ + qb * 256 + wave * 32;
                    P.q = PROJ + rowq * INC + C_QM + h * HD; P.o = OB + rowq * MIXW + (12 + h) * HD;
                    P.ntile = 4; P.n0 = 4; P.k0 = WSP(WS_MKB) + ((size_t)l * MMEM + b * NMEM) * 512 + h * HD; P.v0 = WSP(WS_MVB) + ((size_t)l * MMEM + b * NMEM) * 512 + h * HD; P.ld0 = 512;
                    P.tlo = 0; P.thi = 3;
                } else if (u < 2048) {
                    const int v = u - 1024, b = v >> 7, c = (v >> 1) & 63, g = v & 1, hq = 4 * g + (wave >> 1), i0 = (wave & 1) * 32;
                    const size_t rowq = (size_t)b * SEQ + c * 64 + i0;
                    P.q = PROJ + rowq * INC + C_QA + hq * HD; P.o = OB + rowq * MIXW + hq * HD;
                    const int cfirst = c - 2 > 0 ? c - 2 : 0; P.ntile = c - cfirst + 1; P.n0 = P.ntile;
                    P.k0 = PROJ + ((size_t)b * SEQ + cfirst * 64) * INC + C_KA + g * HD; P.v0 = PROJ + ((size_t)b * SEQ + cfirst * 64) * INC + C_VA + g * HD; P.ld0 = INC;
                    P.tlo = 0; P.thi = P.ntile - 1; P.m0 = AIN(I_SINK)[l * 8 + hq] * LOG2E; P.l0 = 1.f;
                } else if (u < 2080) {
                    const int v = u - 2048, b = v >> 2, h = v & 3; const size_t rowq = (size_t)MP + b * SSEQ;
                    P.q = PROJ + rowq * INC + C_QB + h * HD; P.o = OB + rowq * MIXW + (8 + h) * HD; P.active = (wave == 0);
                    P.ntile = 9; P.n0 = 8; P.k0 = WSP(WS_CBK) + (((size_t)l * SBATCH + b) * 512) * 512 + h * HD; P.v0 = WSP(WS_CBV) + (((size_t)l * SBATCH + b) * 512) * 512 + h * HD; P.ld0 = 512;
                    P.k1 = PROJ + rowq * INC + C_KB + h * HD; P.v1 = PROJ + rowq * INC + C_VB + h * HD; P.nv1 = SSEQ;
                    P.tlo = 0; P.thi = 8; P.bias = 1; bias_h = h;
                } else if (u < 2112) {
                    const int v = u - 2080, b = v >> 2, h = v & 3; const size_t rowq = (size_t)MP + b * SSEQ;
                    P.q = PROJ + rowq * INC + C_QM + h * HD; P.o = OB + rowq * MIXW + (12 + h) * HD; P.active = (wave == 0);
                    P.ntile = 4; P.n0 = 4; P.k0 = WSP(WS_CMK) + (((size_t)l * SBATCH + b) * NMEM) * 512 + h * HD; P.v0 = WSP(WS_CMV) + (((size_t)l * SBATCH + b) * NMEM) * 512 + h * HD; P.ld0 = 512;
                    P.tlo = 0; P.thi = 3;
                } else {
                    const int v = u - 2112, b = v >> 1, g = v & 1, hq = 4 * g + (wave >> 1); const size_t rowq = (size_t)MP + b * SSEQ;
                    P.q = PROJ + rowq * INC + C_QA + hq * HD; P.o = OB + rowq * MIXW + hq * HD; P.active = ((wave & 1) == 0);
                    P.ntile = 3; P.n0 = 2; P.k0 = WSP(WS_CAK) + (((size_t)l * SBATCH + b) * 128) * 256 + g * HD; P.v0 = WSP(WS_CAV) + (((size_t)l * SBATCH + b) * 128) * 256 + g * HD; P.ld0 = 256;
                    P.k1 = PROJ + rowq * INC + C_KA + g * HD; P.v1 = PROJ + rowq * INC + C_VA + g * HD; P.nv1 = SSEQ;
                    P.tlo = 0; P.thi = 2; P.m0 = AIN(I_SINK)[l * 8 + hq] * LOG2E; P.l0 = 1.f;
                }
                att::unit(lds, P, tab, bias_h >= 0 ? AIN(I_REL) + ((size_t)l * 4 + bias_h) * 257 : nullptr, wave);
            }
        }
        GRID_BAR();
        {
            PHASE_IDS();
            pg8::Gemm g{WSP(WS_OB), WSP(WS_W + (size_t)l * LW_END + LW_WOUT), MT, DM, MIXW}; pg8::StaticOrder S; S.init(MT, DM, G, bx);
            EpiResid E{out + O_YP, out + O_YS, out, 1.0f};
            pg8::gemm_phase<EpiResid, pg8::StaticOrder, true, true>(lds, g, S, E, wave);
        }
        GRID_BAR();
        { PHASE_IDS(); for (int m = gw; m < MT; m += NGW) rms_row_to_bf16(out + (size_t)m * DM, AIN(I_NFF2) + (size_t)l * DM, WSP(WS_H) + (size_t)m * DM, lane); }
        GRID_BAR();
        {
            PHASE_IDS();
            pg8::Gemm g{WSP(WS_H), WSP(WS_W + (size_t)l * LW_END + LW_W2A), MT, 2 * DFF, DM}; pg8::StaticOrder S; S.init(MT, 2 * DFF, G, bx);
            EpiSwiGLU E{WSP(WS_HID)};
            pg8::gemm_phase<EpiSwiGLU, pg8::StaticOrder, true, true>(lds, g, S, E, wave);
        }
        GRID_BAR();
        {
            PHASE_IDS();
            pg8::Gemm g{WSP(WS_HID), WSP(WS_W + (size_t)l * LW_END + LW_W2B), MT, DM, DFF}; pg8::StaticOrder S; S.init(MT, DM, G, bx);
            EpiResid E{out + O_YP, out + O_YS, out, 0.5f};
            pg8::gemm_phase<EpiResid, pg8::StaticOrder, true, true>(lds, g, S, E, wave);
        }
        if (l + 1 < DEPTH) {
            GRID_BAR();
            { PHASE_IDS(); for (int m = gw; m < MT; m += NGW) rms_row_to_bf16(out + (size_t)m * DM, AIN(I_NFF1) + (size_t)(l + 1) * DM, WSP(WS_H) + (size_t)m * DM, lane); }
            GRID_BAR();
        }
    }
}

extern "C" void kernel_launch(void* const* d_in, const int* in_sizes, int n_in, void* d_out, int out_size, void* d_ws, size_t ws_size, hipStream_t stream) {
    static int grid = 0;
    if (grid == 0) {
        if (n_in != 23 || (size_t)out_size != O_END || ws_size < WS_END) { fprintf(stderr, "kernel_launch: unexpected shapes (n_in %d out %d ws %zu)\n", n_in, out_size, ws_size); grid = -1; return; }
        int dev = 0, cus = 0;
        if (hipGetDevice(&dev) != hipSuccess || hipDeviceGetAttribute(&cus, hipDeviceAttributeMultiprocessorCount, dev) != hipSuccess) { grid = -1; return; }
        if (hipFuncSetAttribute((const void*)enc_fwd, hipFuncAttributeMaxDynamicSharedMemorySize, LDS_BYTES) != hipSuccess) { fprintf(stderr, "kernel_launch: hipFuncSetAttribute failed\n"); grid = -1; return; }
        int per_cu = 0;
        if (hipOccupancyMaxActiveBlocksPerMultiprocessor(&per_cu, (const void*)enc_fwd, NWAVES * 64, LDS_BYTES) != hipSuccess || per_cu < 1) fprintf(stderr, "kernel_launch: occupancy query reports %d\n", per_cu);
        (void)hipGetLastError();
        grid = cus;
    }
    if (grid < 0) return;
    if (hipMemsetAsync((char*)d_ws + WS_CTL, 0, CTL_ZERO_BYTES, stream) != hipSuccess) return;
    Args a{};
    for (int i = 0; i < 23; ++i) a.in[i] = (const float*)d_in[i];
    a.out = (float*)d_out; a.ws = (unsigned char*)d_ws;
    hipLaunchKernelGGL(enc_fwd, dim3(grid), dim3(NWAVES * 64), LDS_BYTES, stream, a);
}
```

Baseline: 20.91 ms.

## Fold RMSNorm into GEMM epilogues and split-K the small sample-row GEMMs

The RMSNorm gains are folded into the transposed weights, and the per-row rstd scaling moves into the SwiGLU and projection epilogues. The residual GEMM epilogue now writes the bf16 activation and per-row partial sums of squares, which removes the separate RMSNorm phases and their grid barriers. The down-projection and w_out GEMMs for the small decode (sample) rows are split along K across workgroups, with fp32 partials reduced in a short follow-up phase that also computes rstd. This trades extra workspace traffic and normalising an unnormalised bf16 input (a precision change) for fewer grid-wide phases and better load balance on the tail tile.

New measurement: 20.56 ms. Within noise of the previous version (-1.6%).

```diff
diff --git a/kernel.hip b/kernel.hip
--- a/kernel.hip
+++ b/kernel.hip
@@ -17,18 +17,25 @@
 __host__ __device__ __forceinline__ void stage_rc(int b, int& R, int& C) { const int st = b / 1024, sb = b % 1024, swz = sb ^ (((sb >> 9) & 1) << 5); R = (st >> 1) * 16 + swz / 64; C = (st & 1) * 32 + (swz % 64) / 2; }
 __host__ __device__ __forceinline__ int perm32(int rho) { const int n = rho >> 4, i = rho & 15; return 8 * (i >> 2) + 4 * n + (i & 3); }
 
-struct Unit { int pm, pn; };
+struct Unit { int pm, pn, k0, nt; };
 struct Gemm { const bf16_t* A; const bf16_t* Bt; int M, N, K; };
 
 struct StaticOrder {
     int nM, nN, nwg, G, c;
-    __host__ __device__ void init(int M, int N, int G_, int c_) { nM = M / BM; nN = N / BM; nwg = nM * nN; G = G_; c = c_; }
+    __host__ __device__ void init(int M, int N, int K, int G_, int c_) { nM = M / BM; nN = N / BM; nwg = nM * nN; G = G_; c = c_; ntk = K / BK; }
     __host__ __device__ bool next(int i, Unit& u) const {
         const long L = (long)i * G + c; if (L >= nwg) return false;
         int wgid = (int)L; { const int q = nwg / NXCD, r = nwg % NXCD, xcd = wgid % NXCD, off = wgid / NXCD; wgid = (xcd < r ? xcd * (q + 1) : r * (q + 1) + (xcd - r) * q) + off; }
         const int nig = WGM * nN, gid = wgid / nig, fm = gid * WGM, gsz = (nM - fm) < WGM ? (nM - fm) : WGM;
-        u.pm = fm + ((wgid % nig) % gsz); u.pn = (wgid % nig) / gsz; return true;
-    }
+        u.pm = fm + ((wgid % nig) % gsz); u.pn = (wgid % nig) / gsz; u.k0 = 0; u.nt = ntk; return true;
+    }
+    int ntk;
+    __device__ __forceinline__ void a_ready(const Unit&) const {}
+    __device__ __forceinline__ void done(const Unit&) const {}
+};
+struct SplitOrder {
+    int nitem, c, cpu, tpc, nt_total, pm;
+    __device__ bool next(int i, Unit& u) const { if (i > 0 || c >= nitem) return false; const int kc = c % cpu; u.pm = pm; u.pn = c / cpu; u.k0 = kc * tpc; u.nt = (kc == cpu - 1) ? nt_total - kc * tpc : tpc; return true; }
     __device__ __forceinline__ void a_ready(const Unit&) const {}
     __device__ __forceinline__ void done(const Unit&) const {}
 };
@@ -39,7 +46,7 @@
 __device__ __forceinline__ void gemm_phase(PG8_LAS unsigned char* lds, const Gemm g, const Sched& S, const Epi& E, const int wid) {
     const int lane = lane_id_opaque();
     const int tid = wid * 64 + lane, wr = wid >> 2, wc = wid & 3, fr = lane & 15, fq = lane >> 4;
-    const int K = g.K, nt = K / BK;
+    const int K = g.K;
     unsigned voffA[2], voffB[2];
 #pragma unroll
     for (int i = 0; i < 2; ++i) { int R, C; stage_rc(tid * 16 + i * 8192, R, C); const int Rb = Epi::PERM ? ((R & ~31) + perm32(R & 31)) : R;
@@ -73,7 +80,7 @@
 #pragma unroll
                 for (int n = 0; n < 2; ++n) acc[a][b][m][n] = (f32x4){0.f, 0.f, 0.f, 0.f};
     bf16x8 At[4][2], B0[2][2], B1[2][2];
-    const char* cA = (const char*)g.A + (size_t)cur.pm * tstep; const char* cB = (const char*)g.Bt + (size_t)cur.pn * tstep;
+    const char* cA = (const char*)g.A + (size_t)cur.pm * tstep + (size_t)cur.k0 * kstep; const char* cB = (const char*)g.Bt + (size_t)cur.pn * tstep + (size_t)cur.k0 * kstep;
     S.a_ready(cur);
     if constexpr (SP2) {
         PG8_STAGE(PG8_SB(0, 0), cB, voffB); PG8_STAGE(PG8_SB(0, 1), cB + hstep, voffB); PG8_STAGE(PG8_SA(0, 0), cA, voffA); PG8_STAGE(PG8_SA(0, 1), cA + hstep, voffA);
@@ -90,7 +97,8 @@
     }
     for (;;) {
         const bool has_next = S.next(ui + 1, nxt);
-        const char* nA = has_next ? (const char*)g.A + (size_t)nxt.pm * tstep : cA; const char* nB = has_next ? (const char*)g.Bt + (size_t)nxt.pn * tstep : cB;
+        const char* nA = has_next ? (const char*)g.A + (size_t)nxt.pm * tstep + (size_t)nxt.k0 * kstep : cA; const char* nB = has_next ? (const char*)g.Bt + (size_t)nxt.pn * tstep + (size_t)nxt.k0 * kstep : cB;
+        const int nt = cur.nt;
         for (int t = 0; t < nt; t += 2) {
             const bool last = (t == nt - 2);
             const char* a1 = cA + (size_t)(t + 1) * kstep;
@@ -195,7 +203,11 @@
 constexpr size_t WS_HID = WS_CMV + N_CM * 2;
 constexpr size_t WS_PROJ = WS_HID, WS_OB = WS_PROJ + (size_t)MT * INC * 2;
 constexpr size_t SZ_HID = (size_t)MT * DFF * 2, SZ_PO = (size_t)MT * INC * 2 + (size_t)MT * DM * 2;
-constexpr size_t WS_END = WS_HID + (SZ_HID > SZ_PO ? SZ_HID : SZ_PO);
+constexpr size_t WS_PART = WS_HID + (SZ_HID > SZ_PO ? SZ_HID : SZ_PO);
+constexpr size_t WS_RSTD = WS_PART + (size_t)MP * 32 * 4;
+constexpr size_t WS_PARTX = WS_RSTD + (((size_t)MT * 4 + 255) / 256) * 256;
+constexpr int NKC_FF = 21, NKC_OUT = 8, TPC = 4;
+constexpr size_t WS_END = WS_PARTX + (size_t)NKC_FF * MS * DM * 4;
 static_assert(WS_END < (size_t)1400 * MiB, "workspace budget");
 static_assert(WS_W % 256 == 0 && LW_END % 256 == 0 && WS_H % 256 == 0 && WS_HID % 256 == 0 && WS_OB % 256 == 0, "alignment");
 
@@ -278,53 +290,92 @@
 
 struct EpiSwiGLU {
     static constexpr bool PERM = true, AFTER_DRAIN = false;
-    bf16* O;
+    bf16* O; const float* rstd;
     __device__ __forceinline__ void operator()(const pg8::f32x4 (&acc)[2][2][4][2], const pg8::Unit& u, int wr, int wc, int fr, int fq) const {
+        asm volatile("" : "+v"(fr), "+v"(fq));
         const int row0 = u.pm * 256 + wr * 64 + fr, col0 = u.pn * 128 + wc * 32 + 8 * fq;
+        float rs[2][4];
+#pragma unroll
+        for (int ai = 0; ai < 2; ++ai)
+#pragma unroll
+            for (int m = 0; m < 4; ++m) rs[ai][m] = rstd[row0 + ai * 128 + m * 16];
 #pragma unroll
         for (int ai = 0; ai < 2; ++ai)
 #pragma unroll
             for (int m = 0; m < 4; ++m) {
                 bf16* rowp = O + (size_t)(row0 + ai * 128 + m * 16) * DFF + col0;
+                const float r = rs[ai][m];
                 float h[8];
 #pragma unroll
                 for (int n = 0; n < 2; ++n)
 #pragma unroll
-                    for (int j = 0; j < 4; ++j) { const float g = acc[ai][0][m][n][j], up = acc[ai][1][m][n][j];
+                    for (int j = 0; j < 4; ++j) { const float g = acc[ai][0][m][n][j] * r, up = acc[ai][1][m][n][j] * r;
                         const float e = __builtin_amdgcn_exp2f(-g * LOG2E); h[n * 4 + j] = g * __builtin_amdgcn_rcpf(1.0f + e) * up; }
                 v4u w; w.x = pk2(h[0], h[1]); w.y = pk2(h[2], h[3]); w.z = pk2(h[4], h[5]); w.w = pk2(h[6], h[7]);
                 *(v4u*)rowp = w; }
     }
 };
-struct EpiResid {
+struct EpiResidP {
     static constexpr bool PERM = false, AFTER_DRAIN = false;
-    const float* resP; const float* resS; float* dst; float scale;
+    const float* res; float* dst; bf16* xb; float* part; float scale;
     __device__ __forceinline__ void operator()(const pg8::f32x4 (&acc)[2][2][4][2], const pg8::Unit& u, int wr, int wc, int fr, int fq) const {
+        asm volatile("" : "+v"(fr), "+v"(fq));
         const int rloc = wr * 64 + fr, col0 = u.pn * 256 + wc * 32 + 4 * fq;
-        const float* rb = (u.pm < MP / 256) ? resP + (size_t)u.pm * 256 * DM : resS;
-        float* db = dst + (size_t)u.pm * 256 * DM;
+        const float* rb = res + (size_t)u.pm * 256 * DM; float* db = dst + (size_t)u.pm * 256 * DM; bf16* xp = xb + (size_t)u.pm * 256 * DM;
+        float* pp = part + (size_t)u.pm * 256 * 32 + u.pn * 4 + wc;
+#pragma unroll
+        for (int ai = 0; ai < 2; ++ai) {
+            f32x4 r[4][4];
+#pragma unroll
+            for (int m = 0; m < 4; ++m)
+#pragma unroll
+                for (int q = 0; q < 4; ++q) r[m][q] = *(const f32x4*)(rb + (size_t)(rloc + ai * 128 + m * 16) * DM + col0 + (q >> 1) * 128 + (q & 1) * 16);
+#pragma unroll
+            for (int m = 0; m < 4; ++m) { const size_t off = (size_t)(rloc + ai * 128 + m * 16) * DM + col0; float ss = 0.f;
+#pragma unroll
+                for (int q = 0; q < 4; ++q) { const f32x4 v = r[m][q] + acc[ai][q >> 1][m][q & 1] * scale; const int co = (q >> 1) * 128 + (q & 1) * 16;
+                    *(f32x4*)(db + off + co) = v; ss += (v.x * v.x + v.y * v.y) + (v.z * v.z + v.w * v.w);
+                    *(unsigned long long*)(xp + off + co) = (unsigned long long)pk2(v.x, v.y) | ((unsigned long long)pk2(v.z, v.w) << 32); }
+                ss += swz_xor<16>(ss);
+                { auto rr = __builtin_amdgcn_permlane32_swap(__float_as_uint(ss), __float_as_uint(ss), false, false); ss = __uint_as_float(rr[0]) + __uint_as_float(rr[1]); }
+                if (fq == 0) pp[(size_t)(rloc + ai * 128 + m * 16) * 32] = ss; }
+            asm volatile("" ::: "memory"); }
+    }
+};
+struct EpiPartial {
+    static constexpr bool PERM = false, AFTER_DRAIN = false;
+    float* px;
+    __device__ __forceinline__ void operator()(const pg8::f32x4 (&acc)[2][2][4][2], const pg8::Unit& u, int wr, int wc, int fr, int fq) const {
+        asm volatile("" : "+v"(fr), "+v"(fq));
+        const int rloc = wr * 64 + fr, col0 = u.pn * 256 + wc * 32 + 4 * fq;
+        float* db = px + (size_t)(u.k0 / TPC) * MS * DM;
 #pragma unroll
         for (int ai = 0; ai < 2; ++ai)
 #pragma unroll
-            for (int m = 0; m < 4; ++m) { const size_t off = (size_t)(rloc + ai * 128 + m * 16) * DM + col0;
+            for (int m = 0; m < 4; ++m) { float* rowp = db + (size_t)(rloc + ai * 128 + m * 16) * DM + col0;
 #pragma unroll
                 for (int bj = 0; bj < 2; ++bj)
 #pragma unroll
-                    for (int n = 0; n < 2; ++n) { const f32x4 r = *(const f32x4*)(rb + off + bj * 128 + n * 16); *(f32x4*)(db + off + bj * 128 + n * 16) = r + acc[ai][bj][m][n] * scale; }
-                asm volatile("" ::: "memory"); }
+                    for (int n = 0; n < 2; ++n) *(f32x4*)(rowp + bj * 128 + n * 16) = acc[ai][bj][m][n]; }
     }
 };
 struct EpiProj {
     static constexpr bool PERM = true, AFTER_DRAIN = false;
-    bf16* O;
+    bf16* O; const float* rstd;
     __device__ __forceinline__ void operator()(const pg8::f32x4 (&acc)[2][2][4][2], const pg8::Unit& u, int wr, int wc, int fr, int fq) const {
+        asm volatile("" : "+v"(fr), "+v"(fq));
         const int row0 = u.pm * 256 + wr * 64 + fr, col0 = u.pn * 256 + wc * 32 + 8 * fq;
+        float rs[2][4];
 #pragma unroll
         for (int ai = 0; ai < 2; ++ai)
 #pragma unroll
-            for (int m = 0; m < 4; ++m) { bf16* rowp = O + (size_t)(row0 + ai * 128 + m * 16) * INC + col0;
-#pragma unroll
-                for (int bj = 0; bj < 2; ++bj) { const f32x4 v0 = acc[ai][bj][m][0], v1 = acc[ai][bj][m][1];
+            for (int m = 0; m < 4; ++m) rs[ai][m] = rstd[row0 + ai * 128 + m * 16];
+#pragma unroll
+        for (int ai = 0; ai < 2; ++ai)
+#pragma unroll
+            for (int m = 0; m < 4; ++m) { bf16* rowp = O + (size_t)(row0 + ai * 128 + m * 16) * INC + col0; const float r = rs[ai][m];
+#pragma unroll
+                for (int bj = 0; bj < 2; ++bj) { const f32x4 v0 = acc[ai][bj][m][0] * r, v1 = acc[ai][bj][m][1] * r;
                     v4u w; w.x = pk2(v0[0], v0[1]); w.y = pk2(v0[2], v0[3]); w.z = pk2(v1[0], v1[1]); w.w = pk2(v1[2], v1[3]);
                     *(v4u*)(rowp + bj * 128) = w; } }
     }
@@ -333,6 +384,7 @@
     static constexpr bool PERM = false, AFTER_DRAIN = false;
     float* outK;
     __device__ __forceinline__ void operator()(const pg8::f32x4 (&acc)[2][2][4][2], const pg8::Unit& u, int wr, int wc, int fr, int fq) const {
+        asm volatile("" : "+v"(fr), "+v"(fq));
         const int l = u.pn >> 2, part = (u.pn >> 1) & 1, half = u.pn & 1;
         float* base = outK + (size_t)part * (O_MVP - O_MKP) + (size_t)l * MMEM * 512 + (size_t)u.pm * 256 * 512;
         const int rloc = wr * 64 + fr, col0 = half * 256 + wc * 32 + 4 * fq;
@@ -376,6 +428,18 @@
 #pragma unroll
     for (int j = 0; j < 8; ++j) { f32x4 gg = (f32x4){1.f, 1.f, 1.f, 1.f}; if (g) gg = ((const GAS f32x4*)g)[lane + 64 * j];
         o8[64 * j] = (unsigned long long)pk2(v[j].x * rstd * gg.x, v[j].y * rstd * gg.y) | ((unsigned long long)pk2(v[j].z * rstd * gg.z, v[j].w * rstd * gg.w) << 32); }
+}
+
+__device__ __forceinline__ void row_to_bf16_rstd(const float* xrow, bf16* orow, float* rstd_out, int lane) {
+    const GAS f32x4* xr = (const GAS f32x4*)xrow + lane;
+    f32x4 v[8]; float s = 0.f;
+#pragma unroll
+    for (int j = 0; j < 8; ++j) { v[j] = xr[64 * j]; s += (v[j].x * v[j].x + v[j].y * v[j].y) + (v[j].z * v[j].z + v[j].w * v[j].w); }
+    const float rstd = 1.0f / sqrtf(wave_sum(s) * (1.f / DM) + EPS);
+    GAS unsigned long long* o8 = (GAS unsigned long long*)orow + lane;
+#pragma unroll
+    for (int j = 0; j < 8; ++j) o8[64 * j] = (unsigned long long)pk2(v[j].x, v[j].y) | ((unsigned long long)pk2(v[j].z, v[j].w) << 32);
+    if (lane == 0) *rstd_out = rstd;
 }
 
 __constant__ double ROPE_REV[16] = {0.15915494309189535, 0.0700865215877985, 0.03086376340470123, 0.013591370636193905, 0.005985185712713705, 0.002635675898667414,
@@ -561,7 +625,7 @@
                 const float* W = (f ? AIN(I_WFF2I) : AIN(I_WFF1I)) + (size_t)l * DM * 2 * DFF; bf16* WT = (bf16*)(lw + (f ? LW_W2A : LW_W1A));
                 const int nblk = 2 * DFF / 32, kb = r / nblk, nb = r % nblk, nd = nb * 32;
                 const int ns = ((nd & 255) >> 7) * DFF + (nd >> 8) * 128 + (nd & 127);
-                tr_item(W, 2 * DFF, DM, WT, kb * 64, ns, nd, nullptr, scr, lane); continue; }
+                tr_item(W, 2 * DFF, DM, WT, kb * 64, ns, nd, (f ? AIN(I_NFF2) : AIN(I_NFF1)) + (size_t)l * DM, scr, lane); continue; }
             r -= 2 * IT_A;
             if (r < 2 * IT_B) {
                 const int f = r / IT_B; r -= f * IT_B;
@@ -571,7 +635,7 @@
             r -= 2 * IT_B;
             if (r < IT_IN) { const float* W = AIN(I_WIN) + (size_t)l * DM * INC; bf16* WT = (bf16*)(lw + LW_WIN);
                 const int nblk = INC / 32, kb = r / nblk, nb = r % nblk;
-                tr_item(W, INC, DM, WT, kb * 64, nb * 32, nb * 32, nullptr, scr, lane); continue; }
+                tr_item(W, INC, DM, WT, kb * 64, nb * 32, nb * 32, AIN(I_NMIX) + (size_t)l * DM, scr, lane); continue; }
             r -= IT_IN;
             if (r < IT_OUT) { const float* W = AIN(I_WOUT) + (size_t)l * MIXW * DM; bf16* WT = (bf16*)(lw + LW_WOUT);
                 const int nblk = DM / 32, kb = r / nblk, nb = r % nblk;
@@ -591,12 +655,12 @@
         }
         for (int m = gw; m < MMEM; m += NGW) rms_row_to_bf16(AIN(I_MEM) + (size_t)m * DM, nullptr, WSP(WS_AMEM) + (size_t)m * DM, lane);
         for (int m = gw; m < MT; m += NGW) { const float* xr = (m < MP) ? AIN(I_XP) + (size_t)m * DM : AIN(I_XS) + (size_t)(m - MP) * DM;
-            rms_row_to_bf16(xr, AIN(I_NFF1), WSP(WS_H) + (size_t)m * DM, lane); }
+            row_to_bf16_rstd(xr, WSP(WS_H) + (size_t)m * DM, (float*)(ws + WS_RSTD) + m, lane); }
     }
     GRID_BAR();
     {
         PHASE_IDS();
-        pg8::Gemm g{WSP(WS_AMEM), WSP(WS_WMEM), MMEM, DEPTH * 1024, DM}; pg8::StaticOrder S; S.init(MMEM, DEPTH * 1024, G, bx);
+        pg8::Gemm g{WSP(WS_AMEM), WSP(WS_WMEM), MMEM, DEPTH * 1024, DM}; pg8::StaticOrder S; S.init(MMEM, DEPTH * 1024, DM, G, bx);
         EpiMem E{out + O_MKP};
         pg8::gemm_phase<EpiMem, pg8::StaticOrder, true, true>(lds, g, S, E, wave);
     }
@@ -617,27 +681,47 @@
         w.x = pk2(c.x, c.y); w.y = pk2(c.z, c.w); w.z = pk2(d.x, d.y); w.w = pk2(d.z, d.w); *(GAS v4u*)(WSP(WS_MVB) + off) = w;
     } }
 
+#define MINI_PHASE(XS_SRC, NKC, SCALE) do { PHASE_IDS(); \
+        LAS float* red = (LAS float*)lds; const float* px = (const float*)(ws + WS_PARTX); float* rstd = (float*)(ws + WS_RSTD); \
+        for (int r = bx; r < MS; r += G) { const int col = wave * 256 + lane * 4; \
+            f32x4 v = *(const GAS f32x4*)((XS_SRC) + (size_t)r * DM + col); f32x4 sacc = (f32x4){0.f, 0.f, 0.f, 0.f}; \
+            for (int kc = 0; kc < (NKC); ++kc) sacc += *(const GAS f32x4*)(px + ((size_t)kc * MS + r) * DM + col); \
+            v += sacc * (SCALE); \
+            *(GAS f32x4*)(out + O_YS + (size_t)r * DM + col) = v; \
+            *(GAS unsigned long long*)(WSP(WS_H) + (size_t)(MP + r) * DM + col) = (unsigned long long)pk2(v.x, v.y) | ((unsigned long long)pk2(v.z, v.w) << 32); \
+            const float ss = wave_sum((v.x * v.x + v.y * v.y) + (v.z * v.z + v.w * v.w)); \
+            if (lane == 0) red[wave] = ss; \
+            __syncthreads(); \
+            if (tid == 0) { float t = 0.f; for (int w = 0; w < NWAVES; ++w) t += red[w]; rstd[MP + r] = 1.0f / sqrtf(t * (1.f / DM) + EPS); } \
+            __syncthreads(); } \
+        const float* part = (const float*)(ws + WS_PART); \
+        for (int row = gw * 64 + lane; row < MP; row += NGW * 64) { const GAS f32x4* p = (const GAS f32x4*)(part + (size_t)row * 32); f32x4 t = p[0]; \
+            _Pragma("unroll") for (int j = 1; j < 8; ++j) t += p[j]; \
+            rstd[row] = 1.0f / sqrtf(((t.x + t.y) + (t.z + t.w)) * (1.f / DM) + EPS); } } while (0)
+#define FFN_BLOCK(LW_A, LW_B, RES_P, RES_S) do { \
+        { PHASE_IDS(); \
+          pg8::Gemm g{WSP(WS_H), WSP(WS_W + (size_t)l * LW_END + (LW_A)), MT, 2 * DFF, DM}; pg8::StaticOrder S; S.init(MT, 2 * DFF, DM, G, bx); \
+          EpiSwiGLU E{WSP(WS_HID), (const float*)(ws + WS_RSTD)}; \
+          pg8::gemm_phase<EpiSwiGLU, pg8::StaticOrder, true, true>(lds, g, S, E, wave); } \
+        GRID_BAR(); \
+        { PHASE_IDS(); \
+          pg8::Gemm g{WSP(WS_HID), WSP(WS_W + (size_t)l * LW_END + (LW_B)), MP, DM, DFF}; pg8::StaticOrder S; S.init(MP, DM, DFF, G, bx); \
+          EpiResidP E{(RES_P), out, WSP(WS_H), (float*)(ws + WS_PART), 0.5f}; \
+          pg8::gemm_phase<EpiResidP, pg8::StaticOrder, true, true>(lds, g, S, E, wave); } \
+        { PHASE_IDS(); \
+          pg8::Gemm g{WSP(WS_HID), WSP(WS_W + (size_t)l * LW_END + (LW_B)), MT, DM, DFF}; pg8::SplitOrder S{8 * NKC_FF, bx, NKC_FF, TPC, DFF / 64, MP / 256}; \
+          EpiPartial E{(float*)(ws + WS_PARTX)}; \
+          pg8::gemm_phase<EpiPartial, pg8::SplitOrder, true, true>(lds, g, S, E, wave); } \
+        GRID_BAR(); \
+        MINI_PHASE((RES_S), NKC_FF, 0.5f); } while (0)
+
     for (int l = 0; l < DEPTH; ++l) {
-        {
-            PHASE_IDS();
-            pg8::Gemm g{WSP(WS_H), WSP(WS_W + (size_t)l * LW_END + LW_W1A), MT, 2 * DFF, DM}; pg8::StaticOrder S; S.init(MT, 2 * DFF, G, bx);
-            EpiSwiGLU E{WSP(WS_HID)};
-            pg8::gemm_phase<EpiSwiGLU, pg8::StaticOrder, true, true>(lds, g, S, E, wave);
-        }
+        FFN_BLOCK(LW_W1A, LW_W1B, (l == 0 ? AIN(I_XP) : (const float*)out), (l == 0 ? AIN(I_XS) : (const float*)(out + O_YS)));
         GRID_BAR();
         {
             PHASE_IDS();
-            pg8::Gemm g{WSP(WS_HID), WSP(WS_W + (size_t)l * LW_END + LW_W1B), MT, DM, DFF}; pg8::StaticOrder S; S.init(MT, DM, G, bx);
-            EpiResid E{l == 0 ? AIN(I_XP) : out + O_YP, l == 0 ? AIN(I_XS) : out + O_YS, out, 0.5f};
-            pg8::gemm_phase<EpiResid, pg8::StaticOrder, true, true>(lds, g, S, E, wave);
-        }
-        GRID_BAR();
-        { PHASE_IDS(); for (int m = gw; m < MT; m += NGW) rms_row_to_bf16(out + (size_t)m * DM, AIN(I_NMIX) + (size_t)l * DM, WSP(WS_H) + (size_t)m * DM, lane); }
-        GRID_BAR();
-        {
-            PHASE_IDS();
-            pg8::Gemm g{WSP(WS_H), WSP(WS_W + (size_t)l * LW_END + LW_WIN), MT, INC, DM}; pg8::StaticOrder S; S.init(MT, INC, G, bx);
-            EpiProj E{WSP(WS_PROJ)};
+            pg8::Gemm g{WSP(WS_H), WSP(WS_W + (size_t)l * LW_END + LW_WIN), MT, INC, DM}; pg8::StaticOrder S; S.init(MT, INC, DM, G, bx);
+            EpiProj E{WSP(WS_PROJ), (const float*)(ws + WS_RSTD)};
             pg8::gemm_phase<EpiProj, pg8::StaticOrder, true, true>(lds, g, S, E, wave);
         }
         GRID_BAR();
@@ -749,31 +833,21 @@
         GRID_BAR();
         {
             PHASE_IDS();
-            pg8::Gemm g{WSP(WS_OB), WSP(WS_W + (size_t)l * LW_END + LW_WOUT), MT, DM, MIXW}; pg8::StaticOrder S; S.init(MT, DM, G, bx);
-            EpiResid E{out + O_YP, out + O_YS, out, 1.0f};
-            pg8::gemm_phase<EpiResid, pg8::StaticOrder, true, true>(lds, g, S, E, wave);
-        }
-        GRID_BAR();
-        { PHASE_IDS(); for (int m = gw; m < MT; m += NGW) rms_row_to_bf16(out + (size_t)m * DM, AIN(I_NFF2) + (size_t)l * DM, WSP(WS_H) + (size_t)m * DM, lane); }
-        GRID_BAR();
+            pg8::Gemm g{WSP(WS_OB), WSP(WS_W + (size_t)l * LW_END + LW_WOUT), MP, DM, MIXW}; pg8::StaticOrder S; S.init(MP, DM, MIXW, G, bx);
+            EpiResidP E{out, out, WSP(WS_H), (float*)(ws + WS_PART), 1.0f};
+            pg8::gemm_phase<EpiResidP, pg8::StaticOrder, true, true>(lds, g, S, E, wave);
+        }
         {
             PHASE_IDS();
-            pg8::Gemm g{WSP(WS_H), WSP(WS_W + (size_t)l * LW_END + LW_W2A), MT, 2 * DFF, DM}; pg8::StaticOrder S; S.init(MT, 2 * DFF, G, bx);
-            EpiSwiGLU E{WSP(WS_HID)};
-            pg8::gemm_phase<EpiSwiGLU, pg8::StaticOrder, true, true>(lds, g, S, E, wave);
+            pg8::Gemm g{WSP(WS_OB), WSP(WS_W + (size_t)l * LW_END + LW_WOUT), MT, DM, MIXW}; pg8::SplitOrder S{8 * NKC_OUT, bx, NKC_OUT, TPC, MIXW / 64, MP / 256};
+            EpiPartial E{(float*)(ws + WS_PARTX)};
+            pg8::gemm_phase<EpiPartial, pg8::SplitOrder, true, true>(lds, g, S, E, wave);
         }
         GRID_BAR();
-        {
-            PHASE_IDS();
-            pg8::Gemm g{WSP(WS_HID), WSP(WS_W + (size_t)l * LW_END + LW_W2B), MT, DM, DFF}; pg8::StaticOrder S; S.init(MT, DM, G, bx);
-            EpiResid E{out + O_YP, out + O_YS, out, 0.5f};
-            pg8::gemm_phase<EpiResid, pg8::StaticOrder, true, true>(lds, g, S, E, wave);
-        }
-        if (l + 1 < DEPTH) {
-            GRID_BAR();
-            { PHASE_IDS(); for (int m = gw; m < MT; m += NGW) rms_row_to_bf16(out + (size_t)m * DM, AIN(I_NFF1) + (size_t)(l + 1) * DM, WSP(WS_H) + (size_t)m * DM, lane); }
-            GRID_BAR();
-        }
+        MINI_PHASE((const float*)(out + O_YS), NKC_OUT, 1.0f);
+        GRID_BAR();
+        FFN_BLOCK(LW_W2A, LW_W2B, (const float*)out, (const float*)(out + O_YS));
+        if (l + 1 < DEPTH) GRID_BAR();
     }
 }
 
```
